# Kernel optimization log

Measured on AMD Instinct MI355X. Metric: run time of the kernel, lower is better.

Reference implementation:

```python
"""Two-layer hybrid decoder trunk (YOCO-style dual path).

Layer 0 (self path): block-diagonal S5 state-space mixer, Mamba-style widened with a SiLU gate.
Shared K/V: computed once from the residual stream after the last S5 layer (keys, values, forget gates).
Layer 1 (cross path): forgetting attention (FoX) whose queries come from the layer, K/V/forget gates shared.
Every sub-layer: adaLN (shift/scale/gate from conditioning c) around a pre-RMSNorm.

Inputs : x (BATCH, SEQ, D_MODEL) float32, c (BATCH, D_MODEL) float32, plus parameters.
Output : (BATCH, SEQ, D_MODEL).
"""
import math
import jax
import jax.numpy as jnp
from jax import lax

D_MODEL = 1024
BATCH = 8
SEQ = 2048
DEPTH = 2

N_A_LAYERS = DEPTH // 2
N_B_LAYERS = DEPTH - N_A_LAYERS
SSM_WIDTH = D_MODEL
GROUP = 16
N_GROUPS = SSM_WIDTH // GROUP
STATE = 64
DT_MIN = 1e-3
DT_MAX = 1e-1
N_HEADS = 16
HEAD_DIM = D_MODEL // N_HEADS
ATTN_WIDTH = N_HEADS * HEAD_DIM
Q_BLOCK = 128
EPS = 1e-6


def _rms(x, g):
    xf = x.astype(jnp.float32)
    y = xf * lax.rsqrt(jnp.mean(xf * xf, axis=-1, keepdims=True) + EPS)
    return (y * g.astype(jnp.float32)).astype(x.dtype)


def _modulation(c, w, b, n):
    m = jax.nn.silu(c) @ w + b
    return jnp.split(m[:, None, :], n, axis=-1)


def _cplx_combine(e1, e2):
    a1r, a1i, b1r, b1i = e1
    a2r, a2i, b2r, b2i = e2
    ar = a1r * a2r - a1i * a2i
    ai = a1r * a2i + a1i * a2r
    br = a2r * b1r - a2i * b1i + b2r
    bi = a2r * b1i + a2i * b1r + b2i
    return (ar, ai, br, bi)


def _s5_mixer(h, w_in, log_dt, A_re, A_im, B_re, B_im, C_re, C_im, D, w_glu, b_glu, w_out):
    bsz, L, _ = h.shape
    u, z = jnp.split(h @ w_in, 2, axis=-1)
    f32 = jnp.float32
    dt = jnp.exp(log_dt.astype(f32))[:, None]
    ar, ai = A_re.astype(f32), A_im.astype(f32)
    mag = jnp.exp(ar * dt)
    abar_r, abar_i = mag * jnp.cos(ai * dt), mag * jnp.sin(ai * dt)
    den = ar * ar + ai * ai
    nr = abar_r - 1.0
    coef_r = (nr * ar + abar_i * ai) / den
    coef_i = (abar_i * ar - nr * ai) / den
    br, bi = B_re.astype(f32), B_im.astype(f32)
    bb_r = coef_r[..., None] * br - coef_i[..., None] * bi
    bb_i = coef_r[..., None] * bi + coef_i[..., None] * br
    ug = u.astype(f32).reshape(bsz, L, N_GROUPS, GROUP)
    bu_r = jnp.einsum('blgc,gpc->blgp', ug, bb_r)
    bu_i = jnp.einsum('blgc,gpc->blgp', ug, bb_i)
    a_r = jnp.broadcast_to(abar_r[None, None], (1, L, N_GROUPS, STATE))
    a_i = jnp.broadcast_to(abar_i[None, None], (1, L, N_GROUPS, STATE))
    _, _, s_r, s_i = lax.associative_scan(_cplx_combine, (a_r, a_i, bu_r, bu_i), axis=1)
    y = (jnp.einsum('blgp,gcp->blgc', s_r, C_re.astype(f32))
         - jnp.einsum('blgp,gcp->blgc', s_i, C_im.astype(f32)))
    y = y.reshape(bsz, L, SSM_WIDTH) + D.astype(f32) * u.astype(f32)
    y = jax.nn.gelu(y)
    y = y * jax.nn.sigmoid(y @ w_glu.astype(f32) + b_glu.astype(f32))
    y = y * jax.nn.silu(z.astype(f32))
    return y.astype(h.dtype) @ w_out


def _head_rms(t, g):
    tf = t.astype(jnp.float32)
    return tf * lax.rsqrt(jnp.mean(tf * tf, axis=-1, keepdims=True) + EPS) * g.astype(jnp.float32)


def _shared_kv(x, c, g, mod_w, mod_b, kv_w, f_bias, k_norm_g):
    bsz, L, _ = x.shape
    shift, scale = _modulation(c, mod_w, mod_b, 2)
    h = _rms(x, g) * (1.0 + scale) + shift
    kvf = h @ kv_w
    k = kvf[..., :ATTN_WIDTH].reshape(bsz, L, N_HEADS, HEAD_DIM)
    v = kvf[..., ATTN_WIDTH:2 * ATTN_WIDTH].reshape(bsz, L, N_HEADS, HEAD_DIM)
    f_logit = kvf[..., 2 * ATTN_WIDTH:].astype(jnp.float32) + f_bias.astype(jnp.float32)
    k = _head_rms(k, k_norm_g)
    F = jnp.cumsum(jax.nn.log_sigmoid(f_logit), axis=1)
    return k, v, F


def _fox_mixer(h, k, v, F, w_in, q_norm_g, w_out):
    bsz, L, _ = h.shape
    nblk = L // Q_BLOCK
    q, z = jnp.split(h @ w_in, 2, axis=-1)
    q = _head_rms(q.reshape(bsz, L, N_HEADS, HEAD_DIM), q_norm_g) * (HEAD_DIM ** -0.5)
    qb = q.reshape(bsz, nblk, Q_BLOCK, N_HEADS, HEAD_DIM).transpose(1, 0, 3, 2, 4)
    fq = F.reshape(bsz, nblk, Q_BLOCK, N_HEADS).transpose(1, 0, 3, 2)
    kt = k.transpose(0, 2, 1, 3)
    vt = v.astype(jnp.float32).transpose(0, 2, 1, 3)
    fk = F.transpose(0, 2, 1)
    kpos = jnp.arange(L)

    def one_block(args):
        qi, fqi, i = args
        s = jnp.einsum('bhqd,bhkd->bhqk', qi, kt)
        s = s + fqi[..., None] - fk[:, :, None, :]
        qpos = i * Q_BLOCK + jnp.arange(Q_BLOCK)
        s = jnp.where(kpos[None, :] <= qpos[:, None], s, -jnp.inf)
        p = jax.nn.softmax(s, axis=-1)
        return jnp.einsum('bhqk,bhkd->bhqd', p, vt)

    o = lax.map(one_block, (qb, fq, jnp.arange(nblk)))
    o = o.transpose(1, 0, 3, 2, 4).reshape(bsz, L, ATTN_WIDTH)
    o = o * jax.nn.silu(z.astype(jnp.float32))
    return o.astype(h.dtype) @ w_out


def setup_inputs(seed: int = 0) -> dict:
    key = jax.random.key(seed)
    ks = iter(jax.random.split(key, 40))
    f32 = jnp.float32

    def nrm(shape, scale):
        return scale * jax.random.normal(next(ks), shape, f32)

    D, E, G, P, NA, NB = D_MODEL, SSM_WIDTH, N_GROUPS, STATE, N_A_LAYERS, N_B_LAYERS
    AW, H = ATTN_WIDTH, N_HEADS
    inp = {}
    inp['x'] = nrm((BATCH, SEQ, D), 1.0)
    inp['c'] = nrm((BATCH, D), 1.0)
    inp['a_norm_g'] = 1.0 + nrm((NA, D), 0.02)
    inp['a_mod_w'] = nrm((NA, D, 3 * D), 0.5 * D ** -0.5)
    inp['a_mod_b'] = nrm((NA, 3 * D), 0.02)
    inp['a_w_in'] = nrm((NA, D, 2 * E), D ** -0.5)
    inp['a_log_dt'] = jax.random.uniform(next(ks), (NA, G), f32, math.log(DT_MIN), math.log(DT_MAX))
    inp['a_A_re'] = -0.5 + nrm((NA, G, P), 0.01)
    inp['a_A_im'] = math.pi * jnp.broadcast_to(jnp.arange(P, dtype=f32), (NA, G, P)) + nrm((NA, G, P), 0.01)
    inp['a_B_re'] = nrm((NA, G, P, GROUP), (2 * GROUP) ** -0.5)
    inp['a_B_im'] = nrm((NA, G, P, GROUP), (2 * GROUP) ** -0.5)
    inp['a_C_re'] = nrm((NA, G, GROUP, P), 0.5)
    inp['a_C_im'] = nrm((NA, G, GROUP, P), 0.5)
    inp['a_D'] = nrm((NA, E), 1.0)
    inp['a_w_glu'] = nrm((NA, E, E), E ** -0.5)
    inp['a_b_glu'] = nrm((NA, E), 0.02)
    inp['a_w_out'] = nrm((NA, E, D), E ** -0.5)
    inp['kv_norm_g'] = 1.0 + nrm((D,), 0.02)
    inp['kv_mod_w'] = nrm((D, 2 * D), 0.5 * D ** -0.5)
    inp['kv_mod_b'] = nrm((2 * D,), 0.02)
    inp['kv_w'] = nrm((D, 2 * AW + H), D ** -0.5)
    inp['kv_f_bias'] = jax.random.uniform(next(ks), (H,), f32, 1.0, 4.0)
    inp['k_norm_g'] = 1.0 + nrm((HEAD_DIM,), 0.02)
    inp['b_norm_g'] = 1.0 + nrm((NB, D), 0.02)
    inp['b_mod_w'] = nrm((NB, D, 3 * D), 0.5 * D ** -0.5)
    inp['b_mod_b'] = nrm((NB, 3 * D), 0.02)
    inp['b_w_in'] = nrm((NB, D, 2 * AW), D ** -0.5)
    inp['q_norm_g'] = 1.0 + nrm((NB, HEAD_DIM), 0.02)
    inp['b_w_out'] = nrm((NB, AW, D), AW ** -0.5)
    return inp


def reference(x, c, a_norm_g, a_mod_w, a_mod_b, a_w_in, a_log_dt, a_A_re, a_A_im,
              a_B_re, a_B_im, a_C_re, a_C_im, a_D, a_w_glu, a_b_glu, a_w_out,
              kv_norm_g, kv_mod_w, kv_mod_b, kv_w, kv_f_bias, k_norm_g,
              b_norm_g, b_mod_w, b_mod_b, b_w_in, q_norm_g, b_w_out):
    k = v = F = None
    for layer in range(DEPTH):
        if layer < N_A_LAYERS:
            i = layer
            shift, scale, gate = _modulation(c, a_mod_w[i], a_mod_b[i], 3)
            h = _rms(x, a_norm_g[i]) * (1.0 + scale) + shift
            y = _s5_mixer(h, a_w_in[i], a_log_dt[i], a_A_re[i], a_A_im[i], a_B_re[i], a_B_im[i],
                          a_C_re[i], a_C_im[i], a_D[i], a_w_glu[i], a_b_glu[i], a_w_out[i])
            x = x + gate * y
        else:
            if layer == N_A_LAYERS:
                k, v, F = _shared_kv(x, c, kv_norm_g, kv_mod_w, kv_mod_b, kv_w, kv_f_bias, k_norm_g)
            j = layer - N_A_LAYERS
            shift, scale, gate = _modulation(c, b_mod_w[j], b_mod_b[j], 3)
            h = _rms(x, b_norm_g[j]) * (1.0 + scale) + shift
            y = _fox_mixer(h, k, v, F, b_w_in[j], q_norm_g[j], b_w_out[j])
            x = x + gate * y
    return x
```

## Files before the change

kernel.hip:

```cpp
#include <hip/hip_runtime.h>
#include <hip/hip_cooperative_groups.h>
#include <cstdio>
#include <cstdint>
namespace cg = cooperative_groups;
namespace pg8 {
#define PG8_LAS __attribute__((address_space(3)))
typedef unsigned short bf16_t;
typedef short bf16x8 __attribute__((ext_vector_type(8)));
typedef float f32x4 __attribute__((ext_vector_type(4)));
typedef unsigned u32x4 __attribute__((ext_vector_type(4)));
constexpr int BM = 256, BK = 64, HALF = 128, HTB = HALF * BK * 2  , STAGE_BYTES = 8 * HTB, NXCD = 8, WGM = 8;

__host__ __device__ __forceinline__ int lds_byte(int r, int c) { const int st = (r >> 4) * 2 + (c >> 5), rr = r & 15, cc = c & 31, ob = rr * 64 + cc * 2; return st * 1024 + (ob ^ (((ob >> 9) & 1) << 5)); }
__host__ __device__ __forceinline__ void stage_rc(int b, int& R, int& C) { const int st = b / 1024, sb = b % 1024, swz = sb ^ (((sb >> 9) & 1) << 5); R = (st >> 1) * 16 + swz / 64; C = (st & 1) * 32 + (swz % 64) / 2; }
__host__ __device__ __forceinline__ int perm32(int rho) { const int n = rho >> 4, i = rho & 15; return 8 * (i >> 2) + 4 * n + (i & 3); }

struct Unit { int pm, pn; };
struct Gemm { const bf16_t* A; const bf16_t* Bt; int M, N, K; };

struct StaticOrder {
    int nM, nN, nwg, G, c;
    __host__ __device__ void init(int M, int N, int G_, int c_) { nM = M / BM; nN = N / BM; nwg = nM * nN; G = G_; c = c_; }
    __host__ __device__ bool next(int i, Unit& u) const {
        const long L = (long)i * G + c; if (L >= nwg) return false;
        int wgid = (int)L; { const int q = nwg / NXCD, r = nwg % NXCD, xcd = wgid % NXCD, off = wgid / NXCD; wgid = (xcd < r ? xcd * (q + 1) : r * (q + 1) + (xcd - r) * q) + off; }
        const int nig = WGM * nN, gid = wgid / nig, fm = gid * WGM, gsz = (nM - fm) < WGM ? (nM - fm) : WGM;
        u.pm = fm + ((wgid % nig) % gsz); u.pn = (wgid % nig) / gsz; return true;
    }
    __device__ __forceinline__ void a_ready(const Unit&) const {}
    __device__ __forceinline__ void done(const Unit&) const {}
};

__device__ __forceinline__ unsigned cvt_pk_bf16(float lo, float hi) { unsigned r; asm volatile("v_cvt_pk_bf16_f32 %0, %1, %2" : "=v"(r) : "v"(lo), "v"(hi)); return r; }
typedef float f32x2 __attribute__((ext_vector_type(2)));
typedef unsigned u32x4e __attribute__((ext_vector_type(4)));
__device__ __forceinline__ float bf_lo(unsigned u) { return __uint_as_float(u << 16); }
__device__ __forceinline__ float bf_hi(unsigned u) { return __uint_as_float(u & 0xffff0000u); }
__device__ __forceinline__ float sigm(float x) { return __builtin_amdgcn_rcpf(1.0f + __builtin_amdgcn_exp2f(-1.4426950408889634f * x)); }
__device__ __forceinline__ u32x4e pack8(const f32x4& a, const f32x4& b) { u32x4e w; w.x = cvt_pk_bf16(a[0], a[1]); w.y = cvt_pk_bf16(a[2], a[3]); w.z = cvt_pk_bf16(b[0], b[1]); w.w = cvt_pk_bf16(b[2], b[3]); return w; }

struct EpiStore {
    static constexpr bool PERM = true, AFTER_DRAIN = false;
    bf16_t* O; int ldc;
    __device__ __forceinline__ void operator()(const f32x4 (&acc)[2][2][4][2], const Unit& u, int wr, int wc, int fr, int fq) const {
        const int row0 = u.pm * BM + wr * 64 + fr, colb = u.pn * BM + wc * 64 + 8 * fq;
#pragma unroll
        for (int ai = 0; ai < 2; ++ai)
#pragma unroll
            for (int m = 0; m < 4; ++m) { bf16_t* rowp = O + (size_t)(row0 + ai * HALF + m * 16) * ldc + colb;
#pragma unroll
                for (int bj = 0; bj < 2; ++bj) *(u32x4e*)(rowp + bj * 32) = pack8(acc[ai][bj][m][0], acc[ai][bj][m][1]); }
    }
};
struct EpiGlu {
    static constexpr bool PERM = true, AFTER_DRAIN = false;
    const bf16_t* Y1; const bf16_t* Z; const float* bias; bf16_t* O;
    __device__ __forceinline__ void operator()(const f32x4 (&acc)[2][2][4][2], const Unit& u, int wr, int wc, int fr, int fq) const {
        const int row0 = u.pm * BM + wr * 64 + fr, colb = u.pn * BM + wc * 64 + 8 * fq;
        f32x4 bv[2][2];
#pragma unroll
        for (int bj = 0; bj < 2; ++bj)
#pragma unroll
            for (int n = 0; n < 2; ++n) bv[bj][n] = *(const f32x4*)(bias + colb + bj * 32 + 4 * n);
#pragma unroll
        for (int ai = 0; ai < 2; ++ai)
#pragma unroll
            for (int m = 0; m < 4; ++m) { const size_t row = (size_t)(row0 + ai * HALF + m * 16);
#pragma unroll
                for (int bj = 0; bj < 2; ++bj) { const int col = colb + bj * 32;
                    const u32x4e yv = *(const u32x4e*)(Y1 + row * 1024 + col), zv = *(const u32x4e*)(Z + row * 2048 + col);
                    f32x4 o0, o1;
#pragma unroll
                    for (int k = 0; k < 2; ++k) { const float g0 = acc[ai][bj][m][0][2 * k] + bv[bj][0][2 * k], g1 = acc[ai][bj][m][0][2 * k + 1] + bv[bj][0][2 * k + 1];
                        const float z0 = bf_lo(zv[k]), z1 = bf_hi(zv[k]);
                        o0[2 * k] = bf_lo(yv[k]) * sigm(g0) * z0 * sigm(z0); o0[2 * k + 1] = bf_hi(yv[k]) * sigm(g1) * z1 * sigm(z1); }
#pragma unroll
                    for (int k = 0; k < 2; ++k) { const float g0 = acc[ai][bj][m][1][2 * k] + bv[bj][1][2 * k], g1 = acc[ai][bj][m][1][2 * k + 1] + bv[bj][1][2 * k + 1];
                        const float z0 = bf_lo(zv[2 + k]), z1 = bf_hi(zv[2 + k]);
                        o1[2 * k] = bf_lo(yv[2 + k]) * sigm(g0) * z0 * sigm(z0); o1[2 * k + 1] = bf_hi(yv[2 + k]) * sigm(g1) * z1 * sigm(z1); }
                    *(u32x4e*)(O + row * 1024 + col) = pack8(o0, o1); } }
    }
};
struct EpiRes {
    static constexpr bool PERM = true, AFTER_DRAIN = false;
    const float* X; const float* gate; float* OUT;
    __device__ __forceinline__ void operator()(const f32x4 (&acc)[2][2][4][2], const Unit& u, int wr, int wc, int fr, int fq) const {
        const int row0 = u.pm * BM + wr * 64 + fr, colb = u.pn * BM + wc * 64 + 8 * fq;
        const float* gp = gate + (size_t)(u.pm >> 3) * 1024 + colb;
        f32x4 gv[2][2];
#pragma unroll
        for (int bj = 0; bj < 2; ++bj)
#pragma unroll
            for (int n = 0; n < 2; ++n) gv[bj][n] = *(const f32x4*)(gp + bj * 32 + 4 * n);
#pragma unroll
        for (int ai = 0; ai < 2; ++ai)
#pragma unroll
            for (int m = 0; m < 4; ++m) { const size_t off = (size_t)(row0 + ai * HALF + m * 16) * 1024 + colb;
#pragma unroll
                for (int bj = 0; bj < 2; ++bj)
#pragma unroll
                    for (int n = 0; n < 2; ++n) { const f32x4 xv = *(const f32x4*)(X + off + bj * 32 + 4 * n);
                        *(f32x4*)(OUT + off + bj * 32 + 4 * n) = xv + gv[bj][n] * acc[ai][bj][m][n]; } }
    }
};
template <bool SILU> struct EpiHeadNorm {
    static constexpr bool PERM = true, AFTER_DRAIN = false;
    bf16_t* O0; bf16_t* O1; const float* g; float scale;
    __device__ __forceinline__ void operator()(const f32x4 (&acc)[2][2][4][2], const Unit& u, int wr, int wc, int fr, int fq) const {
        const int row0 = u.pm * BM + wr * 64 + fr;
        if (u.pn < 4) {
            const int colb = u.pn * BM + wc * 64 + 8 * fq;
            f32x4 gv[2][2];
#pragma unroll
            for (int bj = 0; bj < 2; ++bj)
#pragma unroll
                for (int n = 0; n < 2; ++n) gv[bj][n] = *(const f32x4*)(g + bj * 32 + 8 * fq + 4 * n) * scale;
#pragma unroll
            for (int ai = 0; ai < 2; ++ai)
#pragma unroll
                for (int m = 0; m < 4; ++m) { float s = 0.f;
#pragma unroll
                    for (int bj = 0; bj < 2; ++bj)
#pragma unroll
                        for (int n = 0; n < 2; ++n) { const f32x4 x = acc[ai][bj][m][n]; s += (x[0] * x[0] + x[1] * x[1]) + (x[2] * x[2] + x[3] * x[3]); }
                    s += __shfl_xor(s, 16); s += __shfl_xor(s, 32);
                    const float r = 1.0f / sqrtf(s * (1.0f / 64.0f) + 1e-6f);
                    bf16_t* rowp = O0 + (size_t)(row0 + ai * HALF + m * 16) * 1024 + colb;
#pragma unroll
                    for (int bj = 0; bj < 2; ++bj) *(u32x4e*)(rowp + bj * 32) = pack8(acc[ai][bj][m][0] * r * gv[bj][0], acc[ai][bj][m][1] * r * gv[bj][1]); }
        } else {
            const int colb = (u.pn - 4) * BM + wc * 64 + 8 * fq;
#pragma unroll
            for (int ai = 0; ai < 2; ++ai)
#pragma unroll
                for (int m = 0; m < 4; ++m) { bf16_t* rowp = O1 + (size_t)(row0 + ai * HALF + m * 16) * 1024 + colb;
#pragma unroll
                    for (int bj = 0; bj < 2; ++bj) { f32x4 a = acc[ai][bj][m][0], b = acc[ai][bj][m][1];
                        if (SILU) {
#pragma unroll
                            for (int k = 0; k < 4; ++k) { a[k] = a[k] * sigm(a[k]); b[k] = b[k] * sigm(b[k]); } }
                        *(u32x4e*)(rowp + bj * 32) = pack8(a, b); } }
        }
    }
};
template <class Epi, class Sched, bool ALIGN_EPI = false, bool SP2 = false>
__device__ __forceinline__ void gemm_phase(PG8_LAS unsigned char* lds, const Gemm g, const Sched& S, const Epi& E) {
    const int tid = threadIdx.x, wid = __builtin_amdgcn_readfirstlane(tid >> 6), lane = tid & 63, wr = wid >> 2, wc = wid & 3, fr = lane & 15, fq = lane >> 4;
    const int K = g.K, nt = K / BK;
    unsigned voffA[2], voffB[2];
#pragma unroll
    for (int i = 0; i < 2; ++i) { int R, C; stage_rc(tid * 16 + i * 8192, R, C); const int Rb = Epi::PERM ? ((R & ~31) + perm32(R & 31)) : R;
        voffA[i] = (unsigned)(R * K + C) * 2u; voffB[i] = (unsigned)(Rb * K + C) * 2u; }
    const size_t kstep = (size_t)(BK * 2);
    const size_t hstep = (size_t)HALF * K * 2;
    const size_t tstep = 2 * hstep;
    const unsigned ldsw = (unsigned)wid * 1024u;
    const int aoff = lds_byte(wr * 64 + fr, fq * 8), boff = lds_byte(wc * 32 + fr, fq * 8);
#define PG8_SA(b, h) (((b) * 2 + (h)) * HTB)
#define PG8_SB(b, h) ((4 + (b) * 2 + (h)) * HTB)
#define PG8_STAGE(bufoff, gbase, voff) do { _Pragma("unroll") for (int _i = 0; _i < 2; ++_i) \
        __builtin_amdgcn_global_load_lds((const unsigned*)((const char*)(gbase) + (voff)[_i]), (PG8_LAS unsigned*)(lds + (bufoff) + ldsw + _i * 8192), 16, 0, 0); } while (0)
#define PG8_LDA(dst, b, h) do { _Pragma("unroll") for (int m = 0; m < 4; ++m) _Pragma("unroll") for (int k = 0; k < 2; ++k) dst[m][k] = *(const PG8_LAS bf16x8*)(lds + PG8_SA(b, h) + aoff + m * 2048 + k * 1024); } while (0)
#define PG8_LDB(dst, b, h) do { _Pragma("unroll") for (int n = 0; n < 2; ++n) _Pragma("unroll") for (int k = 0; k < 2; ++k) dst[n][k] = *(const PG8_LAS bf16x8*)(lds + PG8_SB(b, h) + boff + n * 2048 + k * 1024); } while (0)
#define PG8_MMA(ai, bj, At, Bt) do { __builtin_amdgcn_s_setprio(1); _Pragma("unroll") for (int m = 0; m < 4; ++m) _Pragma("unroll") for (int n = 0; n < 2; ++n) _Pragma("unroll") for (int k = 0; k < 2; ++k) \
        acc[ai][bj][m][n] = __builtin_amdgcn_mfma_f32_16x16x32_bf16(Bt[n][k], At[m][k], acc[ai][bj][m][n], 0, 0, 0); __builtin_amdgcn_s_setprio(0); } while (0)
#define PG8_WAIT_V(n) asm volatile("s_waitcnt vmcnt(" #n ")" ::: "memory")
#define PG8_WAIT_L(n) asm volatile("s_waitcnt lgkmcnt(" #n ")" ::: "memory")
#define PG8_BAR __builtin_amdgcn_s_barrier()
#define PG8_SCHED __builtin_amdgcn_sched_barrier(0)
    Unit cur, nxt; int ui = 0;
    if (!S.next(0, cur)) return;
    f32x4 acc[2][2][4][2];
#pragma unroll
    for (int a = 0; a < 2; ++a)
#pragma unroll
        for (int b = 0; b < 2; ++b)
#pragma unroll
            for (int m = 0; m < 4; ++m)
#pragma unroll
                for (int n = 0; n < 2; ++n) acc[a][b][m][n] = (f32x4){0.f, 0.f, 0.f, 0.f};
    bf16x8 At[4][2], B0[2][2], B1[2][2];
    const char* cA = (const char*)g.A + (size_t)cur.pm * tstep; const char* cB = (const char*)g.Bt + (size_t)cur.pn * tstep;
    S.a_ready(cur);
    if constexpr (SP2) {
        PG8_STAGE(PG8_SB(0, 0), cB, voffB); PG8_STAGE(PG8_SB(0, 1), cB + hstep, voffB); PG8_STAGE(PG8_SA(0, 0), cA, voffA); PG8_STAGE(PG8_SA(0, 1), cA + hstep, voffA);
        if (wr == 1) PG8_BAR;
        PG8_WAIT_V(2); PG8_BAR;
        PG8_STAGE(PG8_SB(1, 0), cB + kstep, voffB); PG8_STAGE(PG8_SA(1, 0), cA + kstep, voffA); PG8_STAGE(PG8_SB(1, 1), cB + hstep + kstep, voffB);
        PG8_WAIT_V(6); PG8_BAR;
    } else {
        PG8_STAGE(PG8_SB(0, 0), cB, voffB); PG8_STAGE(PG8_SA(0, 0), cA, voffA); PG8_STAGE(PG8_SB(0, 1), cB + hstep, voffB); PG8_STAGE(PG8_SA(0, 1), cA + hstep, voffA);
        if (wr == 1) PG8_BAR;
        PG8_WAIT_V(4); PG8_BAR;
        PG8_STAGE(PG8_SB(1, 0), cB + kstep, voffB); PG8_STAGE(PG8_SA(1, 0), cA + kstep, voffA); PG8_STAGE(PG8_SB(1, 1), cB + hstep + kstep, voffB);
        PG8_WAIT_V(6); PG8_BAR;
    }
    for (;;) {
        const bool has_next = S.next(ui + 1, nxt);
        const char* nA = has_next ? (const char*)g.A + (size_t)nxt.pm * tstep : cA; const char* nB = has_next ? (const char*)g.Bt + (size_t)nxt.pn * tstep : cB;
        for (int t = 0; t < nt; t += 2) {
            const bool last = (t == nt - 2);
            const char* a1 = cA + (size_t)(t + 1) * kstep;
            const char* a2 = last ? nA : cA + (size_t)(t + 2) * kstep; const char* b2 = last ? nB : cB + (size_t)(t + 2) * kstep;
            const char* a3 = a2 + kstep; const char* b3 = b2 + kstep;
            if (last && has_next) S.a_ready(nxt);
            if constexpr (SP2) {
            PG8_LDB(B0, 0, 0); PG8_LDB(B1, 0, 1); PG8_SCHED; PG8_LDA(At, 0, 0); PG8_STAGE(PG8_SA(1, 1), a1 + hstep, voffA);
            PG8_WAIT_V(8); PG8_WAIT_L(0); PG8_BAR; PG8_MMA(0, 0, At, B0); PG8_MMA(0, 1, At, B1); PG8_BAR; PG8_SCHED;
            PG8_LDA(At, 0, 1); PG8_STAGE(PG8_SB(0, 0), b2, voffB); PG8_STAGE(PG8_SB(0, 1), b2 + hstep, voffB); PG8_STAGE(PG8_SA(0, 0), a2, voffA);
            PG8_WAIT_V(8); PG8_WAIT_L(0); PG8_BAR; PG8_MMA(1, 0, At, B0); PG8_MMA(1, 1, At, B1); PG8_BAR; PG8_SCHED;
            PG8_LDB(B0, 1, 0); PG8_LDB(B1, 1, 1); PG8_SCHED; PG8_LDA(At, 1, 0); PG8_STAGE(PG8_SA(0, 1), a2 + hstep, voffA);
            PG8_WAIT_V(8); PG8_WAIT_L(0); PG8_BAR; PG8_MMA(0, 0, At, B0); PG8_MMA(0, 1, At, B1); PG8_BAR; PG8_SCHED;
            PG8_LDA(At, 1, 1); PG8_STAGE(PG8_SB(1, 0), b3, voffB); PG8_STAGE(PG8_SB(1, 1), b3 + hstep, voffB); PG8_STAGE(PG8_SA(1, 0), a3, voffA);
            PG8_WAIT_V(8); PG8_WAIT_L(0); PG8_BAR; PG8_MMA(1, 0, At, B0); PG8_MMA(1, 1, At, B1); PG8_BAR; PG8_SCHED;
            } else {
            PG8_LDB(B0, 0, 0); PG8_SCHED; PG8_LDA(At, 0, 0); PG8_STAGE(PG8_SA(1, 1), a1 + hstep, voffA);
            PG8_WAIT_L(8); PG8_BAR; PG8_WAIT_L(0); PG8_MMA(0, 0, At, B0); PG8_BAR; PG8_SCHED;
            PG8_LDB(B1, 0, 1); PG8_STAGE(PG8_SB(0, 0), b2, voffB);
            PG8_BAR; PG8_WAIT_L(0); PG8_MMA(0, 1, At, B1); PG8_BAR;
            PG8_LDA(At, 0, 1); PG8_STAGE(PG8_SA(0, 0), a2, voffA);
            PG8_BAR; PG8_WAIT_L(0); PG8_MMA(1, 0, At, B0); PG8_BAR; PG8_SCHED;
            PG8_STAGE(PG8_SB(0, 1), b2 + hstep, voffB);
            PG8_WAIT_V(6); PG8_BAR; PG8_MMA(1, 1, At, B1); PG8_BAR;
            PG8_LDB(B0, 1, 0); PG8_SCHED; PG8_LDA(At, 1, 0); PG8_STAGE(PG8_SA(0, 1), a2 + hstep, voffA);
            PG8_WAIT_L(8); PG8_BAR; PG8_WAIT_L(0); PG8_MMA(0, 0, At, B0); PG8_BAR; PG8_SCHED;
            PG8_LDB(B1, 1, 1); PG8_STAGE(PG8_SB(1, 0), b3, voffB);
            PG8_BAR; PG8_WAIT_L(0); PG8_MMA(0, 1, At, B1); PG8_BAR;
            PG8_LDA(At, 1, 1); PG8_STAGE(PG8_SA(1, 0), a3, voffA);
            PG8_BAR; PG8_WAIT_L(0); PG8_MMA(1, 0, At, B0); PG8_BAR; PG8_SCHED;
            PG8_STAGE(PG8_SB(1, 1), b3 + hstep, voffB);
            PG8_WAIT_V(6); PG8_BAR; PG8_MMA(1, 1, At, B1); PG8_BAR;
            }
        }
        if constexpr (ALIGN_EPI) { if (wr == 0) PG8_BAR; }
        if constexpr (!Epi::AFTER_DRAIN) { E(acc, cur, wr, wc, fr, fq); S.done(cur); }
        if (!has_next) break;
#pragma unroll
        for (int a = 0; a < 2; ++a)
#pragma unroll
            for (int b = 0; b < 2; ++b)
#pragma unroll
                for (int m = 0; m < 4; ++m)
#pragma unroll
                    for (int n = 0; n < 2; ++n) acc[a][b][m][n] = (f32x4){0.f, 0.f, 0.f, 0.f};
        cur = nxt; cA = nA; cB = nB; ++ui;
        if constexpr (ALIGN_EPI) { if (wr == 1) PG8_BAR; }
    }
    PG8_WAIT_V(0);
    if constexpr (!ALIGN_EPI) { if (wr == 0) PG8_BAR; }
    PG8_BAR;
    if constexpr (Epi::AFTER_DRAIN) { E.fused(acc, cur, wr, wc, fr, fq, lds, wid, lane); S.done(cur); }
#undef PG8_SA
#undef PG8_SB
#undef PG8_STAGE
#undef PG8_LDA
#undef PG8_LDB
#undef PG8_MMA
#undef PG8_WAIT_V
#undef PG8_WAIT_L
#undef PG8_BAR
#undef PG8_SCHED
}
}
#include <hip/hip_bf16.h>
#include <cmath>
namespace attn_body {
using bf16=__hip_bfloat16;
using bf16x8=__attribute__((ext_vector_type(8)))short;
using s16x4=__attribute__((ext_vector_type(4)))short;
using f32x16=__attribute__((ext_vector_type(16)))float;
using u32x4=__attribute__((ext_vector_type(4)))unsigned;
constexpr int BATCH=8,NHEAD=16,SEQ=2048,D=64,DM=NHEAD*D;
constexpr int NW=8,QBLK=32,QB=QBLK*NW,KVBLK=64,NQB=SEQ/QB;
constexpr int ATTN_PITCH=DM, ATTN_UNIT_ROWS=QB;
__device__ __forceinline__ int crow(int r,int hi){return (r&3)+8*(r>>2)+4*hi;}
#define SBAR() __builtin_amdgcn_sched_barrier(0)
__device__ __forceinline__ void cmask(f32x16&p0,f32x16&p1,int jb,int qrel,int hi){
  const float NEG=-INFINITY; int d=qrel-(64*jb+4*hi); asm volatile("":"+v"(d));
  #pragma unroll
  for(int r=0;r<16;++r){const int c=(r&3)+8*(r>>2); if(c>d)p0[r]=NEG; if(c+32>d)p1[r]=NEG;}
}

constexpr int NSLOT=3, SLOTB=8192;
constexpr int LDS_K=0, LDS_V=NSLOT*SLOTB, LDS_WS=2*NSLOT*SLOTB, LDS_OST=LDS_WS+NW*64*4, LDS_FS=LDS_OST+NW*4096, LDS_SCAN=LDS_FS+SEQ*4, LDS_BYTES=LDS_SCAN+256; typedef float f32x4v __attribute__((ext_vector_type(4)));
constexpr float C2=0.125f*1.4426950408889634f;
__device__ __forceinline__ void glds16(const void*gsrc,unsigned lds_dst){unsigned keep;
  asm volatile("s_mov_b32 %0, m0\n\ts_mov_b32 m0, %2\n\ts_nop 0\n\tglobal_load_lds_dwordx4 %1, off\n\ts_mov_b32 m0, %0":"=&s"(keep):"v"(gsrc),"s"(lds_dst):"memory");}
__device__ __forceinline__ float max3f(float a,float b,float c){float r;asm("v_max3_f32 %0, %1, %2, %3":"=v"(r):"v"(a),"v"(b),"v"(c));return r;}
__device__ __forceinline__ float max2f(float a,float b){float r;asm("v_max_f32_e32 %0, %1, %2":"=v"(r):"v"(a),"v"(b));return r;}
__device__ __forceinline__ float fadd_s(float a,float b){float r;asm("v_add_f32_e32 %0, %1, %2":"=v"(r):"v"(a),"v"(b));return r;}
__device__ __forceinline__ float fsub_s(float a,float b){float r;asm("v_sub_f32_e32 %0, %1, %2":"=v"(r):"v"(a),"v"(b));return r;}
typedef float f32x2_t __attribute__((ext_vector_type(2))); typedef __bf16 bf16x2_t __attribute__((ext_vector_type(2)));
__device__ __forceinline__ unsigned cvtpk_s(float lo,float hi){f32x2_t v={lo,hi};bf16x2_t b=__builtin_convertvector(v,bf16x2_t);return __builtin_bit_cast(unsigned,b);}
#define WAIT_BAR(N) asm volatile("s_waitcnt vmcnt(" #N ") lgkmcnt(0)\n\ts_barrier":::"memory")

__device__ __forceinline__ void qkt(f32x16&p0,f32x16&p1,const char*Kslot,const bf16x8*qr,int r32,int hi){
  const char*kb=Kslot+hi*1024+r32*16;
  #pragma unroll
  for(int d0=0;d0<4;++d0){
    const bf16x8 b0=*reinterpret_cast<const bf16x8*>(kb+d0*2048);
    const bf16x8 b1=*reinterpret_cast<const bf16x8*>(kb+d0*2048+512);
    p0=__builtin_amdgcn_mfma_f32_32x32x16_bf16(b0,qr[d0],p0,0,0,0);p1=__builtin_amdgcn_mfma_f32_32x32x16_bf16(b1,qr[d0],p1,0,0,0);}
}
typedef __attribute__((address_space(3))) const char* lds_cptr;
typedef short v4i16_t __attribute__((ext_vector_type(4)));
__device__ __forceinline__ void kload8(bf16x8*kf,lds_cptr kp){
  kf[0]=*(const __attribute__((address_space(3))) bf16x8*)(kp);      kf[1]=*(const __attribute__((address_space(3))) bf16x8*)(kp+512);
  kf[2]=*(const __attribute__((address_space(3))) bf16x8*)(kp+2048); kf[3]=*(const __attribute__((address_space(3))) bf16x8*)(kp+2560);
  kf[4]=*(const __attribute__((address_space(3))) bf16x8*)(kp+4096); kf[5]=*(const __attribute__((address_space(3))) bf16x8*)(kp+4608);
  kf[6]=*(const __attribute__((address_space(3))) bf16x8*)(kp+6144); kf[7]=*(const __attribute__((address_space(3))) bf16x8*)(kp+6656);
}
__device__ __forceinline__ void kload2(bf16x8*kf,lds_cptr kp,int j){ kf[2*j]=*(const __attribute__((address_space(3))) bf16x8*)(kp+j*2048); kf[2*j+1]=*(const __attribute__((address_space(3))) bf16x8*)(kp+j*2048+512); }
__device__ __forceinline__ s16x4 vtr(lds_cptr p){ return __builtin_bit_cast(s16x4,__builtin_amdgcn_ds_read_tr16_b64_v4i16((__attribute__((address_space(3))) v4i16_t*)p)); }
__device__ __forceinline__ float rowmax(const f32x16&p0,const f32x16&p1){
  float a=max3f(p0[0],p0[1],p1[0]),b=max3f(p0[2],p0[3],p1[1]);a=max3f(a,p1[2],p1[3]);
  #pragma unroll
  for(int r=4;r<16;r+=4){a=max3f(a,p0[r],p0[r+1]);b=max3f(b,p0[r+2],p0[r+3]);a=max3f(a,p1[r],p1[r+1]);b=max3f(b,p1[r+2],p1[r+3]);}
  const float m=max2f(a,b);
  auto rr=__builtin_amdgcn_permlane32_swap(__float_as_uint(m),__float_as_uint(m),false,false);
  return max2f(__uint_as_float(rr[0]),__uint_as_float(rr[1]));
}
__device__ __forceinline__ void pv(f32x16*o,int vb,bf16x8 pa0,bf16x8 pa1,bf16x8 pa2,bf16x8 pa3){
  #pragma unroll
  for(int d0=0;d0<2;++d0){s16x4 lo[4],hi[4];
    #pragma unroll
    for(int ks=0;ks<4;++ks){
      asm volatile("ds_read_b64_tr_b16 %0,%1 offset:%c2":"=&v"(lo[ks]):"v"(vb),"i"(d0*4096+ks*1024):"memory");
      asm volatile("ds_read_b64_tr_b16 %0,%1 offset:%c2":"=&v"(hi[ks]):"v"(vb),"i"(d0*4096+ks*1024+512):"memory");}
    asm volatile("s_waitcnt lgkmcnt(0)":::"memory");SBAR();
    #define PK(k) (bf16x8){lo[k][0],lo[k][1],lo[k][2],lo[k][3],hi[k][0],hi[k][1],hi[k][2],hi[k][3]}
    o[d0]=__builtin_amdgcn_mfma_f32_32x32x16_bf16(pa0,PK(0),o[d0],0,0,0);
    o[d0]=__builtin_amdgcn_mfma_f32_32x32x16_bf16(pa1,PK(1),o[d0],0,0,0);
    o[d0]=__builtin_amdgcn_mfma_f32_32x32x16_bf16(pa2,PK(2),o[d0],0,0,0);
    o[d0]=__builtin_amdgcn_mfma_f32_32x32x16_bf16(pa3,PK(3),o[d0],0,0,0);
    #undef PK
  }
}

#ifndef ATTN_STORE16
#define ATTN_STORE16(p,v) (*(u32x4*)(p)=(v))
#endif
template<int THRL> __device__ __forceinline__ void attn_unit(int b,int h,int qb,const bf16*Q,const bf16*__restrict__ K,const bf16*__restrict__ V,bf16*O,const bf16*__restrict__ SZ,char*shm){
  const int tid=threadIdx.x,lane=tid&63,r32=lane&31,hi=lane>>5; const int wid=__builtin_amdgcn_readfirstlane(tid>>6);
  const long rowbase=(long)b*SEQ; const int q0=qb*QB;
  const bf16*Qw=Q+(rowbase+q0+wid*QBLK)*DM+h*D;
  const bf16*Kh=K+rowbase*DM+h*D,*Vh=V+rowbase*DM+h*D;
  const unsigned lds0=(unsigned)(uintptr_t)shm;
  float*wsf=(float*)(shm+LDS_WS)+wid*64;
  const bf16*ksrc=Kh+(long)lane*DM+wid*8;
  const bf16*vsrc=Vh+(long)(16*(wid&3)+(lane>>2))*DM+(wid>>2)*32+(lane&3)*8;
  const unsigned kdst=lds0+LDS_K+wid*1024, vdst=lds0+LDS_V+wid*1024;
  #define DMA_K(t,slot) glds16(ksrc+(long)(t)*KVBLK*DM,(unsigned)__builtin_amdgcn_readfirstlane(kdst+(slot)))
  #define DMA_V(t,slot) glds16(vsrc+(long)(t)*KVBLK*DM,(unsigned)__builtin_amdgcn_readfirstlane(vdst+(slot)))
  const int vb0=(int)(lds0+LDS_V)+((lane>>4)&1)*32+(lane&3)*8+(4*hi+((lane&15)>>2))*64;
  const char*Kbase=shm+LDS_K; bf16x8 kf[8];
  const lds_cptr shm3=(lds_cptr)shm; const lds_cptr kp0=shm3+LDS_K+hi*1024+r32*16; const lds_cptr vp0=shm3+LDS_V+((lane>>4)&1)*32+(lane&3)*8+(4*hi+((lane&15)>>2))*64;
  const int NT=(q0+QB)/KVBLK;
  DMA_K(0,0);DMA_V(0,0);DMA_K(1,SLOTB);
  bf16x8 qr[4];
  #pragma unroll
  for(int d0=0;d0<4;++d0)qr[d0]=*reinterpret_cast<const bf16x8*>(&Qw[(long)r32*DM+d0*16+hi*8]);
  float l_reg=0.f;f32x16 o[2];o[0]=f32x16{};o[1]=f32x16{};
  const int qrel=wid*QBLK+r32;
  const __attribute__((address_space(3))) float* Fs3=(const __attribute__((address_space(3))) float*)((lds_cptr)shm+LDS_FS);
  float fqm=Fs3[q0+qrel];
  #define BIAS(C0,C1,t) do{ const __attribute__((address_space(3))) f32x4v* fk_=(const __attribute__((address_space(3))) f32x4v*)(Fs3+(t)*64+4*hi); \
    _Pragma("unroll") for(int i_=0;i_<4;++i_){ const f32x4v a_=fk_[2*i_], b_=fk_[2*i_+8]; \
      _Pragma("unroll") for(int k_=0;k_<4;++k_){ C0[4*i_+k_]=fqm-a_[k_]; C1[4*i_+k_]=fqm-b_[k_]; } } }while(0)
  #define CMASK(P0,P1,t) do{int jb_=(t)-(NT-4); if(jb_>=0)cmask(P0,P1,jb_,qrel,hi);}while(0)
  bool resc=false;
  #define START(P0,P1) do{ const float rm=rowmax(P0,P1); resc=false; \
    { const float dl=rm; fqm=fsub_s(fqm,dl); \
      _Pragma("unroll") for(int r=0;r<16;++r){P0[r]=fsub_s(P0[r],dl);P1[r]=fsub_s(P1[r],dl);} } \
    _Pragma("unroll") for(int r=0;r<16;++r)P0[r]=__builtin_amdgcn_exp2f(P0[r]); }while(0)
  #define RESC() do{ if(resc){ asm volatile("s_waitcnt lgkmcnt(0)":::"memory"); \
      _Pragma("unroll") for(int d_=0;d_<2;++d_) _Pragma("unroll") for(int r=0;r<16;++r)o[d_][r]*=wsf[crow(r,hi)]; } }while(0)
  f32x16 pA0,pA1,pB0,pB1;
  int sl_prev=0,sl_cur=0,sl_next=SLOTB;
  #define ROT() do{sl_prev=sl_cur;sl_cur=sl_next;sl_next=(sl_next==(NSLOT-1)*SLOTB)?0:sl_next+SLOTB;}while(0)
  DMA_K(2,2*SLOTB);
  WAIT_BAR(3);
  BIAS(pA0,pA1,0); qkt(pA0,pA1,Kbase,qr,r32,hi);asm volatile("s_nop 15\n\ts_nop 7":"+v"(pA0),"+v"(pA1));CMASK(pA0,pA1,0);
  START(pA0,pA1);
  _Pragma("unroll") for(int r=0;r<16;++r)pA1[r]=__builtin_amdgcn_exp2f(pA1[r]);
  WAIT_BAR(0);
  DMA_K(3,0);DMA_V(1,SLOTB);
  ROT();
  kload8(kf,kp0+sl_cur);
  WAIT_BAR(2);
  s16x4 vlo[8],vhi[8]; u32x4 pw0,pw1,pw2,pw3;
  #define PKW(P,B) cvtpk_s(P[B],P[B+1])
  #define PAF(k) __builtin_bit_cast(bf16x8,pw##k)
  #define VFR(i) (bf16x8){vlo[i][0],vlo[i][1],vlo[i][2],vlo[i][3],vhi[i][0],vhi[i][1],vhi[i][2],vhi[i][3]}
  #define PIN(x) asm volatile("":"+v"(x))
  #define MX3(a,b,c) __builtin_fmaxf(__builtin_fmaxf((a),(b)),(c))
  #define GAPA(MF,A0,A1,A2,A3,W0,W1,PW) do{ MF; sacc+=A0; sacc+=A1; sacc+=A2; sacc+=A3; PIN(sacc); W0; W1; PIN(PW); SBAR(); }while(0)
  #define EX(v) __builtin_amdgcn_exp2f(v)
  #define GAPB(MF,X,B) do{ MF; X[B]=EX(X[B]); X[B+1]=EX(X[B+1]); X[B+2]=EX(X[B+2]); X[B+3]=EX(X[B+3]); PIN(X); SBAR(); }while(0)
  #define VRD(i) do{ vlo[i]=vtr(vp_+(((i)>>2)*4096+((i)&3)*1024)); vhi[i]=vtr(vp_+(((i)>>2)*4096+((i)&3)*1024+512)); }while(0)
  #define KRD(G,j) do{ if(G){ kload2(kf,kp0+sl_next,j); SBAR(); } }while(0)
  #define STEP(C0,C1,P0,P1,t,GK,GV,GL) do{ SBAR(); BIAS(C0,C1,t); SBAR(); \
    const lds_cptr vp_=vp0+sl_prev; \
    VRD(0); SBAR(); float sacc=(P0[0]+P0[1]); \
    GAPA(C0=__builtin_amdgcn_mfma_f32_32x32x16_bf16(kf[0],qr[0],C0,0,0,0), P0[2],P0[3],P0[4],P0[5],     pw0[0]=PKW(P0,0), pw0[1]=PKW(P0,2), pw0); \
    VRD(4); SBAR(); GAPA(C1=__builtin_amdgcn_mfma_f32_32x32x16_bf16(kf[1],qr[0],C1,0,0,0), P0[6],P0[7],P0[8],P0[9],     pw0[2]=PKW(P0,4), pw0[3]=PKW(P0,6), pw0); \
    VRD(1); SBAR(); GAPA(C0=__builtin_amdgcn_mfma_f32_32x32x16_bf16(kf[2],qr[1],C0,0,0,0),   P0[10],P0[11],P0[12],P0[13], pw1[0]=PKW(P0,8), pw1[1]=PKW(P0,10), pw1); \
    VRD(5); SBAR(); GAPA(C1=__builtin_amdgcn_mfma_f32_32x32x16_bf16(kf[3],qr[1],C1,0,0,0),   P0[14],P0[15],P1[0],P1[1],   pw1[2]=PKW(P0,12),pw1[3]=PKW(P0,14), pw1); \
    VRD(2); SBAR(); GAPA(C0=__builtin_amdgcn_mfma_f32_32x32x16_bf16(kf[4],qr[2],C0,0,0,0),   P1[2],P1[3],P1[4],P1[5],     pw2[0]=PKW(P1,0), pw2[1]=PKW(P1,2), pw2); \
    VRD(6); SBAR(); GAPA(C1=__builtin_amdgcn_mfma_f32_32x32x16_bf16(kf[5],qr[2],C1,0,0,0),   P1[6],P1[7],P1[8],P1[9],     pw2[2]=PKW(P1,4), pw2[3]=PKW(P1,6), pw2); \
    VRD(3); SBAR(); GAPA(C0=__builtin_amdgcn_mfma_f32_32x32x16_bf16(kf[6],qr[3],C0,0,0,0),   P1[10],P1[11],P1[12],P1[13], pw3[0]=PKW(P1,8), pw3[1]=PKW(P1,10), pw3); \
    VRD(7); SBAR(); GAPA(C1=__builtin_amdgcn_mfma_f32_32x32x16_bf16(kf[7],qr[3],C1,0,0,0),   P1[14],P1[15],0.f,0.f,       pw3[2]=PKW(P1,12),pw3[3]=PKW(P1,14), pw3); \
    l_reg+=sacc; \
    if(GK){DMA_K((t)+3,sl_cur);} if(GV){DMA_V((t)+1,sl_next);} \
    CMASK(C0,C1,t); \
    { float a=MX3(C0[0],C0[1],C1[0]),b=MX3(C0[2],C0[3],C1[1]); a=MX3(a,C1[2],C1[3]); \
      _Pragma("unroll") for(int r=4;r<16;r+=4){a=MX3(a,C0[r],C0[r+1]);b=MX3(b,C0[r+2],C0[r+3]);a=MX3(a,C1[r],C1[r+1]);b=MX3(b,C1[r+2],C1[r+3]);} \
      float rm=__builtin_fmaxf(a,b); { auto rr=__builtin_amdgcn_permlane32_swap(__float_as_uint(rm),__float_as_uint(rm),false,false); rm=__builtin_fmaxf(__uint_as_float(rr[0]),__uint_as_float(rr[1])); } \
      resc=false; \
      if(__builtin_expect(__any(rm>(float)THRL),0)){ const float dl=__builtin_fmaxf(rm,0.f); fqm-=dl; \
        _Pragma("unroll") for(int r=0;r<16;++r){C0[r]-=dl;C1[r]-=dl;} \
        const float f=__builtin_amdgcn_exp2f(-dl); l_reg*=f; if(hi==0)wsf[r32]=f; resc=true; } } \
    SBAR(); \
    GAPB(o[0]=__builtin_amdgcn_mfma_f32_32x32x16_bf16(PAF(0),VFR(0),o[0],0,0,0), C0,0); \
    GAPB(o[1]=__builtin_amdgcn_mfma_f32_32x32x16_bf16(PAF(0),VFR(4),o[1],0,0,0), C0,4); \
    KRD(GL,0); GAPB(o[0]=__builtin_amdgcn_mfma_f32_32x32x16_bf16(PAF(1),VFR(1),o[0],0,0,0), C0,8); \
    KRD(GL,1); GAPB(o[1]=__builtin_amdgcn_mfma_f32_32x32x16_bf16(PAF(1),VFR(5),o[1],0,0,0), C0,12); \
    KRD(GL,2); GAPB(o[0]=__builtin_amdgcn_mfma_f32_32x32x16_bf16(PAF(2),VFR(2),o[0],0,0,0), C1,0); \
    KRD(GL,3); GAPB(o[1]=__builtin_amdgcn_mfma_f32_32x32x16_bf16(PAF(2),VFR(6),o[1],0,0,0), C1,4); \
    GAPB(o[0]=__builtin_amdgcn_mfma_f32_32x32x16_bf16(PAF(3),VFR(3),o[0],0,0,0), C1,8); \
    GAPB(o[1]=__builtin_amdgcn_mfma_f32_32x32x16_bf16(PAF(3),VFR(7),o[1],0,0,0), C1,12); \
    }while(0)
  int t=1;
  #undef CMASK
  #define CMASK(P0,P1,t) do{}while(0)
  for(;t+5<NT;t+=2){
    STEP(pB0,pB1,pA0,pA1,t,true,true,true);     WAIT_BAR(2); RESC(); ROT();
    STEP(pA0,pA1,pB0,pB1,t+1,true,true,true);   WAIT_BAR(2); RESC(); ROT();
  }
  #undef CMASK
  #define CMASK(P0,P1,t) do{int jb_=(t)-(NT-4); if(jb_>=0)cmask(P0,P1,jb_,qrel,hi);}while(0)
  #define ENDW(tt) do{ if((tt)+3<NT){WAIT_BAR(2);} else if((tt)+2<NT){WAIT_BAR(1);} else {WAIT_BAR(0);} }while(0)
  for(;t+1<NT;t+=2){
    STEP(pB0,pB1,pA0,pA1,t,(t+3<NT),(t+1<NT),(t+1<NT));       ENDW(t);   RESC(); ROT();
    STEP(pA0,pA1,pB0,pB1,t+1,(t+4<NT),(t+2<NT),(t+2<NT));     ENDW(t+1); RESC(); ROT();
  }
  STEP(pB0,pB1,pA0,pA1,NT-1,false,false,false); RESC();
  { float sacc=pB0[0]+pB0[1]; _Pragma("unroll") for(int r=2;r<16;++r)sacc+=pB0[r]; _Pragma("unroll") for(int r=0;r<16;++r)sacc+=pB1[r]; l_reg+=sacc;
    pw0=(u32x4){PKW(pB0,0),PKW(pB0,2),PKW(pB0,4),PKW(pB0,6)};pw1=(u32x4){PKW(pB0,8),PKW(pB0,10),PKW(pB0,12),PKW(pB0,14)};pw2=(u32x4){PKW(pB1,0),PKW(pB1,2),PKW(pB1,4),PKW(pB1,6)};pw3=(u32x4){PKW(pB1,8),PKW(pB1,10),PKW(pB1,12),PKW(pB1,14)};
    SBAR(); pv(o,vb0+sl_cur,PAF(0),PAF(1),PAF(2),PAF(3)); }
  #undef PKW
  #undef PAF
  #undef VFR
  #undef PIN
  #undef MX3
  #undef GAPA
  #undef GAPB
  #undef EX
  #undef VRD
  #undef KRD
  #undef STEP
  #undef ENDW
  {auto rr=__builtin_amdgcn_permlane32_swap(__float_as_uint(l_reg),__float_as_uint(l_reg),false,false);l_reg=__uint_as_float(rr[0])+__uint_as_float(rr[1]);}
  if(hi==0)wsf[32+r32]=l_reg;asm volatile("s_waitcnt lgkmcnt(0)":::"memory");
  float rli[16];
  #pragma unroll
  for(int r=0;r<16;++r)rli[r]=__builtin_amdgcn_rcpf(wsf[32+crow(r,hi)]);
  bf16*Ow=O+(rowbase+q0+wid*QBLK)*DM+h*D;
  { bf16*stg=(bf16*)(shm+LDS_OST)+wid*2048;
    #pragma unroll
    for(int r=0;r<16;++r){const int orow=crow(r,hi);
      #pragma unroll
      for(int d0=0;d0<2;++d0)stg[orow*64+d0*32+r32]=__float2bfloat16(o[d0][r]*rli[r]);}
    asm volatile("s_waitcnt lgkmcnt(0)":::"memory");
    const bf16*SZw=SZ+(rowbase+q0+wid*QBLK)*DM+h*D;
    #pragma unroll
    for(int i=0;i<4;++i){const int row=i*8+(lane>>3),ch=lane&7; const u32x4 v=*(const u32x4*)(stg+row*64+ch*8); const u32x4 g=*(const u32x4*)(SZw+(long)row*DM+ch*8); u32x4 w;
      #pragma unroll
      for(int k=0;k<4;++k){ const float a0=__uint_as_float(v[k]<<16)*__uint_as_float(g[k]<<16), a1=__uint_as_float(v[k]&0xffff0000u)*__uint_as_float(g[k]&0xffff0000u); w[k]=cvtpk_s(a0,a1); }
      ATTN_STORE16(Ow+(long)row*DM+ch*8,w);} }
  asm volatile("s_waitcnt lgkmcnt(0)\n\ts_barrier":::"memory");
  #undef DMA_K
  #undef DMA_V
  #undef CMASK
  #undef START
  #undef RESC
  #undef ROT
  #undef BIAS
}
constexpr int ATTN_LDS_BYTES=LDS_BYTES;
struct AttnTensors { const bf16* Q; const bf16* K; const bf16* V; bf16* O; const bf16* SZ; const float* LF; };
template<int THRL=8> __device__ __forceinline__ void attn_phase(char*lds,const AttnTensors&T,int vcu,int G){
  #pragma unroll 1
  for(int task=vcu;task<BATCH*NHEAD*2;task+=G){
    int tid=threadIdx.x; asm volatile("":"+v"(tid)); const int lane=tid&63,wid=tid>>6;
    const int bh=task>>1,s=task&1,b=bh/NHEAD,h=bh%NHEAD;
    { __attribute__((address_space(3))) float* Fs=(__attribute__((address_space(3))) float*)((lds_cptr)lds+LDS_FS);
      __attribute__((address_space(3))) float* WT=(__attribute__((address_space(3))) float*)((lds_cptr)lds+LDS_SCAN);
      const float* lf=T.LF+((long)b*SEQ+4*tid)*NHEAD+h;
      const float v0=lf[0],v1=lf[NHEAD],v2=lf[2*NHEAD],v3=lf[3*NHEAD];
      const float p1=v0+v1,p2=p1+v2,p3=p2+v3; float x=p3;
      #pragma unroll
      for(int off=1;off<64;off<<=1){const float y=__shfl_up(x,off); if(lane>=off)x+=y;}
      if(lane==63)WT[wid]=x;
      __syncthreads();
      float offs=0.f;
      #pragma unroll
      for(int w=0;w<NW;++w){const float tv=WT[w]; if(w<wid)offs+=tv;}
      const float ex=x-p3+offs; const float L2E=1.4426950408889634f;
      f32x4v o4; o4[0]=(ex+v0)*L2E; o4[1]=(ex+p1)*L2E; o4[2]=(ex+p2)*L2E; o4[3]=(ex+p3)*L2E;
      *(__attribute__((address_space(3))) f32x4v*)(Fs+4*tid)=o4;
      __syncthreads(); }
    #pragma unroll 1
    for(int i=0;i<4;++i){ const int qb=(i==0)?7-s:(i==1)?s:(i==2)?4+s:3-s;
      attn_unit<THRL>(b,h,qb,T.Q,T.K,T.V,T.O,T.SZ,lds); }
  }
}
#undef SBAR
#undef WAIT_BAR
}
#define GAS __attribute__((address_space(1)))
#define LAS __attribute__((address_space(3)))
typedef unsigned short bf16u;
typedef unsigned v4u __attribute__((ext_vector_type(4)));
typedef float f32x4 __attribute__((ext_vector_type(4)));
typedef float f32x16 __attribute__((ext_vector_type(16)));
typedef short bf16x8 __attribute__((ext_vector_type(8)));
#define LDS_WAIT() asm volatile("s_waitcnt lgkmcnt(0)" ::: "memory")

constexpr int NWAVES = 8;
constexpr int BATCH = 8, SEQ = 2048, D = 1024, M = BATCH * SEQ, NG = 64, NST = 64, NH = 16;
constexpr float EPS = 1e-6f;
constexpr float C2 = 0.125f * 1.4426950408889634f;

constexpr size_t MiB = 1u << 20;
constexpr size_t WS_W_IN_A = 0 * MiB, WS_W_GLU = 4 * MiB, WS_W_OUT_A = 6 * MiB, WS_W_KV = 8 * MiB, WS_W_IN_B = 12 * MiB, WS_W_OUT_B = 16 * MiB;
constexpr size_t WS_W_F = 18 * MiB;
constexpr size_t WS_MODP = 19 * MiB;
constexpr size_t WS_GATE = 21 * MiB;
constexpr size_t WS_ABAR = 21 * MiB + 128 * 1024, WS_AL = WS_ABAR + 32 * 1024, WS_BFRAG = WS_AL + 32 * 1024, WS_CFRAG = WS_BFRAG + 256 * 1024;
constexpr size_t WS_CTL = 21 * MiB + 768 * 1024, CTL_ZERO_BYTES = 16384;
constexpr size_t WS_E = 22 * MiB;
constexpr size_t WS_UZ = 24 * MiB;
constexpr size_t WS_K = 24 * MiB, WS_V = 56 * MiB;
constexpr size_t WS_R2 = 88 * MiB;
constexpr size_t WS_R3 = 120 * MiB;
constexpr size_t WS_QO = 152 * MiB, WS_SZ = 184 * MiB;
constexpr size_t WS_LF = 216 * MiB;
constexpr size_t WS_END = 217 * MiB;
constexpr int LDS_BYTES = 147456;

__device__ __forceinline__ unsigned f2bf(float f) { unsigned u = __builtin_bit_cast(unsigned, f); return (u + 0x7fffu + ((u >> 16) & 1u)) >> 16; }
__device__ __forceinline__ unsigned pk2(float lo, float hi) { return f2bf(lo) | (f2bf(hi) << 16); }
__device__ __forceinline__ float wave_sum(float v) {
#pragma unroll
    for (int o = 1; o < 64; o <<= 1) v += __shfl_xor(v, o);
    return v;
}
__host__ __device__ __forceinline__ int phys_row(int n) { const int q = n & 255; return (n - q) + 128 * ((q >> 5) & 1) + 32 * (q >> 6) + (q & 31); }

struct Args { const float* in[29]; float* out; unsigned char* ws; };

__device__ __forceinline__ void p0_transpose_item(const float* W, int ldw, int K, int N, bf16u* WT, LAS float* scr, int item, int lane) {
    const int nblk = N / 32, kb = item / nblk, nb = item % nblk, k0 = 64 * kb, n0 = 32 * nb;
#pragma unroll 8
    for (int i = 0; i < 32; ++i) { const int kk = 2 * i + (lane >> 5); scr[kk * 33 + (lane & 31)] = W[(size_t)(k0 + kk) * ldw + n0 + (lane & 31)]; }
    LDS_WAIT(); asm volatile("" ::: "memory");
    const int c = lane & 7; const int pr0 = phys_row(n0);
#pragma unroll
    for (int j = 0; j < 4; ++j) { const int n = (lane >> 3) + 8 * j; const LAS float* s = scr + (8 * c) * 33 + n;
        v4u o; o.x = pk2(s[0 * 33], s[1 * 33]); o.y = pk2(s[2 * 33], s[3 * 33]); o.z = pk2(s[4 * 33], s[5 * 33]); o.w = pk2(s[6 * 33], s[7 * 33]);
        *(v4u*)(WT + (size_t)(pr0 + n) * K + k0 + 8 * c) = o; }
    LDS_WAIT(); asm volatile("" ::: "memory");
}

__device__ __forceinline__ void sincos_d(double x, double& s, double& c) {
    const double kq = rint(x * 0.63661977236758134308), r = fma(-kq, 1.57079632679489661923, x) - kq * 6.123233995736766e-17, r2 = r * r;
    double sp = -7.6471637318198165e-13; sp = fma(sp, r2, 1.6059043836821613e-10); sp = fma(sp, r2, -2.5052108385441720e-08); sp = fma(sp, r2, 2.7557319223985893e-06);
    sp = fma(sp, r2, -1.9841269841269841e-04); sp = fma(sp, r2, 8.3333333333333332e-03); sp = fma(sp, r2, -1.6666666666666666e-01); sp = fma(sp * r2, r, r);
    double cp = 4.7794773323873853e-14; cp = fma(cp, r2, -1.1470745597729725e-11); cp = fma(cp, r2, 2.0876756987868100e-09); cp = fma(cp, r2, -2.7557319223985888e-07);
    cp = fma(cp, r2, 2.4801587301587302e-05); cp = fma(cp, r2, -1.3888888888888889e-03); cp = fma(cp, r2, 4.1666666666666664e-02); cp = fma(cp, r2, -0.5); cp = fma(cp, r2, 1.0);
    const int q = ((int)kq) & 3;
    s = (q == 0) ? sp : (q == 1) ? cp : (q == 2) ? -sp : -cp;
    c = (q == 0) ? cp : (q == 1) ? -sp : (q == 2) ? -cp : sp;
}

#define XB_TMO      128
#define XB_XCNT(j)  (256  + 64 * (j))
#define XB_XSUB(j)  (1280 + 64 * (j))
#define XB_XGEN(j)  (2304 + 64 * (j))
#define XB_TOP      3328
#define XB_TOPGEN   3392
#define XCD_BAR_WORDS 3456
#define XB_SPIN_CAP (1u << 18)

__device__ __forceinline__ unsigned xb_ld(unsigned* p)              { return __hip_atomic_load(p, __ATOMIC_RELAXED, __HIP_MEMORY_SCOPE_AGENT); }
__device__ __forceinline__ unsigned xb_add(unsigned* p, unsigned v) { return __hip_atomic_fetch_add(p, v, __ATOMIC_RELAXED, __HIP_MEMORY_SCOPE_AGENT); }
__device__ __forceinline__ unsigned xb_xcc_id() { return (unsigned)__builtin_amdgcn_s_getreg((3 << 11) | 20) & 0xFu; }
#define XB_SPIN(cond, bar) do { unsigned _sp = 0; while (cond) { __builtin_amdgcn_s_sleep(1); \
    if ((++_sp & 255u) == 0u) { if (xb_ld(&(bar)[XB_TMO])) break; if (_sp > XB_SPIN_CAP) { atomicAdd(&(bar)[XB_TMO], 1u); break; } } } } while (0)

struct XcdBarrier {
    unsigned* bar; unsigned x;
    volatile LAS unsigned* st;
};

__device__ __forceinline__ XcdBarrier xcd_barrier_post(unsigned* bar, volatile LAS unsigned* st) {
    XcdBarrier b; b.bar = bar; b.x = xb_xcc_id(); b.st = st;
    if (threadIdx.x == 0) (void)xb_add(&bar[XB_XCNT(b.x)], 1u);
    return b;
}
__device__ __forceinline__ void xcd_barrier_complete(unsigned* bar, unsigned x, unsigned& nloc, unsigned& nx) {
    const unsigned G = gridDim.x * gridDim.y * gridDim.z;
    unsigned sum, cnt, mine, sp = 0u;
    for (;;) {
        sum = 0u; cnt = 0u; mine = 0u;
#pragma unroll
        for (unsigned j = 0; j < 16; ++j) { const unsigned c = xb_ld(&bar[XB_XCNT(j)]); sum += c; cnt += (c > 0u) ? 1u : 0u; mine = (j == x) ? c : mine; }
        if (sum == G) break;
        __builtin_amdgcn_s_sleep(1);
        if ((++sp & 255u) == 0u) { if (xb_ld(&bar[XB_TMO])) break; if (sp > XB_SPIN_CAP) { atomicAdd(&bar[XB_TMO], 1u); break; } }
    }
    nloc = mine > 0u ? mine : 1u; nx = cnt > 0u ? cnt : 1u;
}

__device__ __forceinline__ void xcd_barrier(const XcdBarrier& b) {
    asm volatile("s_waitcnt vmcnt(0)" ::: "memory");
    __syncthreads();
    if (threadIdx.x == 0) {
        unsigned* bar = b.bar;
        __builtin_amdgcn_s_waitcnt(0);
        unsigned nloc = b.st[0], nx = b.st[1];
        if (nloc == 0u) { xcd_barrier_complete(bar, b.x, nloc, nx); b.st[0] = nloc; b.st[1] = nx; }
        const unsigned old = xb_add(&bar[XB_XSUB(b.x)], 1u);
        const unsigned gen = old / nloc;
        if (old + 1u == (gen + 1u) * nloc) {
            __builtin_amdgcn_fence(__ATOMIC_RELEASE, "agent");
            asm volatile("s_waitcnt vmcnt(0)" ::: "memory");
            const unsigned og = xb_add(&bar[XB_TOP], 1u);
            const unsigned tg = og / nx;
            if (og + 1u == (tg + 1u) * nx) xb_add(&bar[XB_TOPGEN], 1u);
            else XB_SPIN(xb_ld(&bar[XB_TOPGEN]) == tg, bar);
            __builtin_amdgcn_fence(__ATOMIC_ACQUIRE, "agent");
            xb_add(&bar[XB_XGEN(b.x)], 1u);
            asm volatile("s_waitcnt vmcnt(0)" ::: "memory");
        } else {
            XB_SPIN(xb_ld(&bar[XB_XGEN(b.x)]) == gen, bar);
            __builtin_amdgcn_fence(__ATOMIC_ACQUIRE, "agent");
            asm volatile("s_waitcnt vmcnt(0)" ::: "memory");
        }
    }
    __syncthreads();
}
#ifndef PH_MASK
#define PH_MASK 0x3ff
#endif
__device__ __forceinline__ float sigm_f(float x) { return __builtin_amdgcn_rcpf(1.0f + __builtin_amdgcn_exp2f(-1.4426950408889634f * x)); }
__device__ __forceinline__ float gelu_tanh(float y) { const float t = 1.5957691216057308f * (y + 0.044715f * y * y * y); return y * sigm_f(t); }
__device__ __forceinline__ int crow16(int r, int hi) { return (r & 3) + 8 * (r >> 2) + 4 * hi; }

template <int NOUT> __device__ __forceinline__ void norm_rows(const float* X, int v, int wave, int lane, const LAS float* GS0, const LAS float* SH0, bf16u* O0, const LAS float* GS1, const LAS float* SH1, bf16u* O1) {
    f32x4 gs0[4], sh0[4], gs1[4], sh1[4];
#pragma unroll
    for (int j = 0; j < 4; ++j) { gs0[j] = *(const LAS f32x4*)(GS0 + 256 * j + 4 * lane); sh0[j] = *(const LAS f32x4*)(SH0 + 256 * j + 4 * lane);
        if (NOUT == 2) { gs1[j] = *(const LAS f32x4*)(GS1 + 256 * j + 4 * lane); sh1[j] = *(const LAS f32x4*)(SH1 + 256 * j + 4 * lane); } }
#pragma unroll 2
    for (int i = 0; i < 8; ++i) { const size_t row = (size_t)(64 * v + 8 * wave + i);
        const f32x4* xr = (const f32x4*)(X + row * D) + lane;
        f32x4 x[4]; float s = 0.f;
#pragma unroll
        for (int j = 0; j < 4; ++j) { x[j] = xr[64 * j]; s += (x[j].x * x[j].x + x[j].y * x[j].y) + (x[j].z * x[j].z + x[j].w * x[j].w); }
        const float r = 1.0f / sqrtf(wave_sum(s) * (1.0f / D) + EPS);
        unsigned long long* o0 = (unsigned long long*)(O0 + row * D) + lane;
#pragma unroll
        for (int j = 0; j < 4; ++j) { const f32x4 h = x[j] * r * gs0[j] + sh0[j]; o0[64 * j] = (unsigned long long)pk2(h.x, h.y) | ((unsigned long long)pk2(h.z, h.w) << 32); }
        if (NOUT == 2) { unsigned long long* o1 = (unsigned long long*)(O1 + row * D) + lane;
#pragma unroll
            for (int j = 0; j < 4; ++j) { const f32x4 h = x[j] * r * gs1[j] + sh1[j]; o1[64 * j] = (unsigned long long)pk2(h.x, h.y) | ((unsigned long long)pk2(h.z, h.w) << 32); } }
    }
}
__device__ __forceinline__ void mod_vectors(const float* MODP, const float* bias, const float* g, int b, int cbase, LAS float* GS, LAS float* SH, int tid) {
    for (int k = tid; k < D; k += NWAVES * 64) { float sh = bias[k], sc = bias[D + k];
#pragma unroll
        for (int ks = 0; ks < 8; ++ks) { const float* p = MODP + (size_t)(ks * 8 + b) * 8192 + cbase + k; sh += p[0]; sc += p[D]; }
        GS[k] = g[k] * (1.0f + sc); SH[k] = sh; }
}

template <int PASS> __device__ __forceinline__ void s5_scan(LAS unsigned char* lds, const bf16u* UZ, bf16u* Y1, const float2* ABAR, const float2* AL, const bf16u* BFRAG, const bf16u* CFRAG, float4* E, const float* Dvec, int gw, int NGW, int wave, int lane) {
    LAS unsigned char* Sl = lds + wave * 8704;
    const int j = lane & 31, hi = lane >> 5;
    for (int task = gw; task < 2048; task += NGW) {
        const int seg = task & 7, g = (task >> 3) & 63, bp = task >> 9;
        const float2 a0 = ABAR[g * 64 + j], a1 = ABAR[g * 64 + 32 + j];
        bf16x8 bfr[4], cfr[4];
#pragma unroll
        for (int c = 0; c < 4; ++c) bfr[c] = *(const bf16x8*)(BFRAG + ((size_t)(g * 4 + c) * 64 + lane) * 8);
        if (PASS == 1) {
#pragma unroll
            for (int c = 0; c < 4; ++c) cfr[c] = *(const bf16x8*)(CFRAG + ((size_t)(g * 4 + c) * 64 + lane) * 8); }
        const int seqA = (j >> 2) & 1, timeA = (j & 3) + 4 * (j >> 3);
        const bf16u* ap = UZ + ((size_t)((bp + 4 * seqA) * SEQ + seg * 256 + timeA)) * 2048 + g * 16 + 8 * hi;
        float s0r = 0.f, s0i = 0.f, s1r = 0.f, s1i = 0.f;
        if (PASS == 1) { const float2 l0 = AL[g * 64 + j], l1 = AL[g * 64 + 32 + j];
            for (int k = 0; k < seg; ++k) { const float4 e = E[((size_t)((bp * 64 + g) * 8 + k)) * 64 + lane];
                const float n0r = l0.x * s0r - l0.y * s0i + e.x, n0i = l0.x * s0i + l0.y * s0r + e.y; s0r = n0r; s0i = n0i;
                const float n1r = l1.x * s1r - l1.y * s1i + e.z, n1i = l1.x * s1i + l1.y * s1r + e.w; s1r = n1r; s1i = n1i; } }
        const float dv = (PASS == 1) ? Dvec[g * 16 + (lane & 15)] : 0.f;
        bf16x8 a_next = *(const bf16x8*)ap;
#pragma unroll 1
        for (int tile = 0; tile < 16; ++tile) {
            const bf16x8 a = a_next; if (tile < 15) a_next = *(const bf16x8*)(ap + (size_t)(tile + 1) * 16 * 2048);
            f32x16 acc[4];
#pragma unroll
            for (int c = 0; c < 4; ++c) { f32x16 z = {}; acc[c] = __builtin_amdgcn_mfma_f32_32x32x16_bf16(a, bfr[c], z, 0, 0, 0); }
#pragma unroll
            for (int r = 0; r < 16; ++r) {
                const float n0r = a0.x * s0r - a0.y * s0i + acc[0][r], n0i = a0.x * s0i + a0.y * s0r + acc[1][r]; s0r = n0r; s0i = n0i; acc[0][r] = n0r; acc[1][r] = n0i;
                const float n1r = a1.x * s1r - a1.y * s1i + acc[2][r], n1i = a1.x * s1i + a1.y * s1r + acc[3][r]; s1r = n1r; s1i = n1i; acc[2][r] = n1r; acc[3][r] = n1i; }
            if (PASS == 1) {
#pragma unroll
                for (int r = 0; r < 16; ++r) { const int row = crow16(r, hi);
                    *(LAS unsigned*)(Sl + row * 272 + 4 * j) = pg8::cvt_pk_bf16(acc[0][r], acc[1][r]);
                    *(LAS unsigned*)(Sl + row * 272 + 128 + 4 * j) = pg8::cvt_pk_bf16(acc[2][r], acc[3][r]); }
                LDS_WAIT();
                f32x4 Y[2] = {{0.f, 0.f, 0.f, 0.f}, {0.f, 0.f, 0.f, 0.f}};
#pragma unroll
                for (int mt = 0; mt < 2; ++mt)
#pragma unroll
                    for (int ks = 0; ks < 4; ++ks) { const bf16x8 af = *(const LAS bf16x8*)(Sl + (16 * mt + (lane & 15)) * 272 + (32 * ks + 8 * (lane >> 4)) * 2);
                        Y[mt] = __builtin_amdgcn_mfma_f32_16x16x32_bf16(af, cfr[ks], Y[mt], 0, 0, 0); }
                LDS_WAIT();
                const int ch = lane & 15, lq = lane >> 4;
#pragma unroll
                for (int mt = 0; mt < 2; ++mt)
#pragma unroll
                    for (int q = 0; q < 4; ++q) { const int time = q + 8 * mt + 4 * (lq >> 1), bb = bp + 4 * (lq & 1);
                        const size_t tok = (size_t)bb * SEQ + seg * 256 + tile * 16 + time;
                        const float uval = __uint_as_float((unsigned)UZ[tok * 2048 + g * 16 + ch] << 16);
                        const float y = gelu_tanh(Y[mt][q] + dv * uval);
                        Y1[tok * D + g * 16 + ch] = (bf16u)f2bf(y); }
            }
        }
        if (PASS == 0) E[((size_t)((bp * 64 + g) * 8 + seg)) * 64 + lane] = make_float4(s0r, s0i, s1r, s1i);
    }
}

__global__ void __launch_bounds__(NWAVES * 64, 2) fwd_mega(Args args) {
    extern __shared__ __attribute__((aligned(16))) unsigned char lds_raw[];
    cg::grid_group grid = cg::this_grid();
    LAS unsigned char* lds = (LAS unsigned char*)lds_raw;
    const int tid = threadIdx.x, lane = tid & 63, wave = __builtin_amdgcn_readfirstlane(tid >> 6);
    const int G = gridDim.x, bx = blockIdx.x;
    const int vcu = (G % 8 == 0) ? (bx % 8) * (G / 8) + bx / 8 : bx;
    const int gw = vcu * NWAVES + wave, NGW = G * NWAVES;
    unsigned char* ws = args.ws;
    const float* x = args.in[0]; const float* cnd = args.in[1];
    bf16u* W_IN_A = (bf16u*)(ws + WS_W_IN_A); bf16u* W_GLU = (bf16u*)(ws + WS_W_GLU); bf16u* W_OUT_A = (bf16u*)(ws + WS_W_OUT_A);
    bf16u* W_KV = (bf16u*)(ws + WS_W_KV); bf16u* W_IN_B = (bf16u*)(ws + WS_W_IN_B); bf16u* W_OUT_B = (bf16u*)(ws + WS_W_OUT_B); bf16u* W_F = (bf16u*)(ws + WS_W_F);
    float* MODP = (float*)(ws + WS_MODP); float* GATE = (float*)(ws + WS_GATE);
    float2* ABAR = (float2*)(ws + WS_ABAR); float2* AL = (float2*)(ws + WS_AL); bf16u* BFRAG = (bf16u*)(ws + WS_BFRAG); bf16u* CFRAG = (bf16u*)(ws + WS_CFRAG);
    float4* E = (float4*)(ws + WS_E);
    bf16u* UZ = (bf16u*)(ws + WS_UZ); bf16u* KB = (bf16u*)(ws + WS_K); bf16u* VB = (bf16u*)(ws + WS_V);
    bf16u* R2 = (bf16u*)(ws + WS_R2); bf16u* R3 = (bf16u*)(ws + WS_R3); bf16u* QO = (bf16u*)(ws + WS_QO); bf16u* SZ = (bf16u*)(ws + WS_SZ);
    float* LF = (float*)(ws + WS_LF);
    float* out = args.out;
    volatile LAS unsigned* MISC = (volatile LAS unsigned*)(lds + 131072 + 320);
    if (tid < 32) MISC[tid] = 0u;
    __syncthreads();
    XcdBarrier bar = xcd_barrier_post((unsigned*)(ws + WS_CTL), MISC + 8);
    if (args.ws == nullptr) grid.sync();
#define GRID_BAR() xcd_barrier(bar)

#if (PH_MASK >> 0) & 1
    {
        LAS float* SC = (LAS float*)(lds + 73728);
        for (int idx = tid; idx < 8 * D; idx += NWAVES * 64) { const int b = idx >> 10, k = idx & 1023; const float cv = cnd[idx]; SC[k * 8 + b] = cv * sigm_f(cv); }
        __syncthreads();
        LAS float* scr = (LAS float*)(lds + wave * 8704);
        constexpr int I_2048 = (D / 64) * (2048 / 32), I_1024 = (D / 64) * (1024 / 32);
        constexpr int NT_ITEMS = 3 * I_2048 + 3 * I_1024, NITEMS = NT_ITEMS + 1024;
        for (int it = gw; it < NITEMS; it += NGW) {
            int r = it;
            if (r < NT_ITEMS) {
                if (r < I_2048) { p0_transpose_item(args.in[5], 2048, D, 2048, W_IN_A, scr, r, lane); continue; } r -= I_2048;
                if (r < I_2048) { p0_transpose_item(args.in[20], 2064, D, 2048, W_KV, scr, r, lane); continue; } r -= I_2048;
                if (r < I_2048) { p0_transpose_item(args.in[26], 2048, D, 2048, W_IN_B, scr, r, lane); continue; } r -= I_2048;
                if (r < I_1024) { p0_transpose_item(args.in[14], 1024, D, 1024, W_GLU, scr, r, lane); continue; } r -= I_1024;
                if (r < I_1024) { p0_transpose_item(args.in[16], 1024, D, 1024, W_OUT_A, scr, r, lane); continue; } r -= I_1024;
                p0_transpose_item(args.in[28], 1024, D, 1024, W_OUT_B, scr, r, lane); continue;
            }
            r -= NT_ITEMS;
            const int col = (r >> 3) * 64 + lane, ks = r & 7;
            const float* W; int ldw, cc;
            if (col < 3072) { W = args.in[3]; ldw = 3072; cc = col; } else if (col < 5120) { W = args.in[18]; ldw = 2048; cc = col - 3072; } else { W = args.in[24]; ldw = 3072; cc = col - 5120; }
            float acc8[8] = {0.f, 0.f, 0.f, 0.f, 0.f, 0.f, 0.f, 0.f};
            const float* wp = W + (size_t)(ks * 128) * ldw + cc;
#pragma unroll 8
            for (int k = 0; k < 128; ++k) { const float w = wp[(size_t)k * ldw];
                const f32x4 s0 = *(const LAS f32x4*)(SC + (ks * 128 + k) * 8), s1 = *(const LAS f32x4*)(SC + (ks * 128 + k) * 8 + 4);
                acc8[0] += s0.x * w; acc8[1] += s0.y * w; acc8[2] += s0.z * w; acc8[3] += s0.w * w; acc8[4] += s1.x * w; acc8[5] += s1.y * w; acc8[6] += s1.z * w; acc8[7] += s1.w * w; }
#pragma unroll
            for (int b = 0; b < 8; ++b) MODP[(size_t)(ks * 8 + b) * 8192 + col] = acc8[b];
        }
        const int gtid = vcu * (NWAVES * 64) + tid, NGT = G * NWAVES * 64;
        for (int idx = gtid; idx < 16 * D; idx += NGT) { const int jf = idx >> 10, k = idx & 1023; W_F[idx] = (bf16u)f2bf(args.in[20][(size_t)k * 2064 + 2048 + jf]); }
        for (int idx = gtid; idx < NG * NST; idx += NGT) {
            const int g = idx >> 6, p = idx & 63;
            const double dt = exp((double)args.in[6][g]), ar = (double)args.in[7][idx], ai = (double)args.in[8][idx];
            const double mag = exp(ar * dt); double sn, cs; sincos_d(ai * dt, sn, cs);
            const double abr = mag * cs, abi = mag * sn, den = ar * ar + ai * ai, nr = abr - 1.0;
            const double cr = (nr * ar + abi * ai) / den, ci = (abi * ar - nr * ai) / den;
            ABAR[idx] = make_float2((float)abr, (float)abi);
            double pr = abr, pi = abi;
#pragma unroll 1
            for (int q = 0; q < 8; ++q) { const double t = pr * pr - pi * pi; pi = 2.0 * pr * pi; pr = t; }
            AL[idx] = make_float2((float)pr, (float)pi);
            const float* Bre = args.in[9] + (size_t)idx * 16; const float* Bim = args.in[10] + (size_t)idx * 16;
            const int c0 = (p >> 5) * 2;
#pragma unroll 1
            for (int ch = 0; ch < 16; ++ch) { const double br = Bre[ch], bi = Bim[ch]; const double bbr = cr * br - ci * bi, bbi = cr * bi + ci * br;
                const int l = (ch >> 3) * 32 + (p & 31), jj = ch & 7;
                BFRAG[((size_t)(g * 4 + c0) * 64 + l) * 8 + jj] = (bf16u)f2bf((float)bbr); BFRAG[((size_t)(g * 4 + c0 + 1) * 64 + l) * 8 + jj] = (bf16u)f2bf((float)bbi); }
#pragma unroll 1
            for (int ch = 0; ch < 16; ++ch) { const float cre = args.in[11][(size_t)(g * 16 + ch) * 64 + p], cim = args.in[12][(size_t)(g * 16 + ch) * 64 + p];
#pragma unroll
                for (int ri = 0; ri < 2; ++ri) { const int kap = 2 * p + ri, ks2 = kap >> 5, l = ((kap & 31) >> 3) * 16 + ch, jj = kap & 7;
                    CFRAG[((size_t)(g * 4 + ks2) * 64 + l) * 8 + jj] = (bf16u)f2bf(ri == 0 ? cre : -cim); } }
        }
    }
#endif
    GRID_BAR();

#if (PH_MASK >> 1) & 1
    {
        if (tid < 64) { const int idx = vcu * 64 + tid; if (idx < 2 * 8 * D) { const int which = idx >> 13, b = (idx >> 10) & 7, n = idx & 1023;
                const int col = which == 0 ? 2048 + n : 5120 + 2048 + n; float s = which == 0 ? args.in[4][2048 + n] : args.in[25][2048 + n];
#pragma unroll
                for (int ks = 0; ks < 8; ++ks) s += MODP[(size_t)(ks * 8 + b) * 8192 + col];
                GATE[idx] = s; } }
        LAS float* GS = (LAS float*)lds; LAS float* SH = GS + D;
        for (int v = vcu; v < M / 64; v += G) {
            __syncthreads();
            mod_vectors(MODP, args.in[4], args.in[2], v >> 5, 0, GS, SH, tid);
            __syncthreads();
            norm_rows<1>(x, v, wave, lane, GS, SH, R2, GS, SH, R2);
        }
    }
#endif
    GRID_BAR();

#if (PH_MASK >> 2) & 1
    { pg8::Gemm g{R2, W_IN_A, M, 2048, D}; pg8::StaticOrder S; S.init(M, 2048, G, bx); pg8::EpiStore Ep{UZ, 2048};
      pg8::gemm_phase<pg8::EpiStore, pg8::StaticOrder, true, true>(lds, g, S, Ep); }
#endif
    GRID_BAR();

#if (PH_MASK >> 3) & 1
    s5_scan<0>(lds, UZ, R2, ABAR, AL, BFRAG, CFRAG, E, args.in[13], gw, NGW, wave, lane);
#endif
    GRID_BAR();
    s5_scan<1>(lds, UZ, R2, ABAR, AL, BFRAG, CFRAG, E, args.in[13], gw, NGW, wave, lane);
    GRID_BAR();

#if (PH_MASK >> 4) & 1
    { pg8::Gemm g{R2, W_GLU, M, 1024, D}; pg8::StaticOrder S; S.init(M, 1024, G, bx); pg8::EpiGlu Ep{R2, UZ + 1024, args.in[15], R3};
      pg8::gemm_phase<pg8::EpiGlu, pg8::StaticOrder, true, true>(lds, g, S, Ep); }
#endif
    GRID_BAR();

#if (PH_MASK >> 5) & 1
    { pg8::Gemm g{R3, W_OUT_A, M, 1024, D}; pg8::StaticOrder S; S.init(M, 1024, G, bx); pg8::EpiRes Ep{x, GATE, out};
      pg8::gemm_phase<pg8::EpiRes, pg8::StaticOrder, true, true>(lds, g, S, Ep); }
#endif
    GRID_BAR();

#if (PH_MASK >> 6) & 1
    {
        LAS float* GS0 = (LAS float*)lds; LAS float* SH0 = GS0 + D; LAS float* GS1 = SH0 + D; LAS float* SH1 = GS1 + D;
        for (int v = vcu; v < M / 64; v += G) {
            __syncthreads();
            mod_vectors(MODP, args.in[19], args.in[17], v >> 5, 3072, GS0, SH0, tid);
            mod_vectors(MODP, args.in[25], args.in[23], v >> 5, 5120, GS1, SH1, tid);
            __syncthreads();
            norm_rows<2>(out, v, wave, lane, GS0, SH0, R2, GS1, SH1, R3);
        }
    }
#endif
    GRID_BAR();

#if (PH_MASK >> 7) & 1
    {
        for (int t = gw; t < M / 16; t += NGW) {
            f32x4 acc = {0.f, 0.f, 0.f, 0.f};
            const bf16u* ap = R2 + (size_t)(16 * t + (lane & 15)) * D + 8 * (lane >> 4); const bf16u* bp = W_F + (size_t)(lane & 15) * D + 8 * (lane >> 4);
#pragma unroll 8
            for (int ks = 0; ks < 32; ++ks) acc = __builtin_amdgcn_mfma_f32_16x16x32_bf16(*(const bf16x8*)(ap + ks * 32), *(const bf16x8*)(bp + ks * 32), acc, 0, 0, 0);
            const float fb = args.in[21][lane & 15];
#pragma unroll
            for (int r = 0; r < 4; ++r) { const float xl = acc[r] + fb; const float ls = fminf(xl, 0.f) - log1pf(__expf(-fabsf(xl)));
                LF[(size_t)(16 * t + 4 * (lane >> 4) + r) * NH + (lane & 15)] = ls; }
        }
        { pg8::Gemm g{R2, W_KV, M, 2048, D}; pg8::StaticOrder S; S.init(M, 2048, G, bx); pg8::EpiHeadNorm<false> Ep{KB, VB, args.in[22], 1.0f};
          pg8::gemm_phase<pg8::EpiHeadNorm<false>, pg8::StaticOrder, true, true>(lds, g, S, Ep); }
        { pg8::Gemm g{R3, W_IN_B, M, 2048, D}; pg8::StaticOrder S; S.init(M, 2048, G, bx); pg8::EpiHeadNorm<true> Ep{QO, SZ, args.in[27], C2};
          pg8::gemm_phase<pg8::EpiHeadNorm<true>, pg8::StaticOrder, true, true>(lds, g, S, Ep); }
    }
#endif
    GRID_BAR();

#if (PH_MASK >> 8) & 1
    { const attn_body::AttnTensors AT{(const attn_body::bf16*)QO, (const attn_body::bf16*)KB, (const attn_body::bf16*)VB, (attn_body::bf16*)QO, (const attn_body::bf16*)SZ, LF};
      attn_body::attn_phase<8>((char*)lds_raw, AT, vcu, G); }
#endif
    GRID_BAR();

#if (PH_MASK >> 9) & 1
    { pg8::Gemm g{QO, W_OUT_B, M, 1024, D}; pg8::StaticOrder S; S.init(M, 1024, G, bx); pg8::EpiRes Ep{out, GATE + 8 * D, out};
      pg8::gemm_phase<pg8::EpiRes, pg8::StaticOrder, true, true>(lds, g, S, Ep); }
#endif
}

extern "C" void kernel_launch(void* const* d_in, const int* in_sizes, int n_in, void* d_out, int out_size, void* d_ws, size_t ws_size, hipStream_t stream) {
    static int grid = 0;
    if (grid == 0) {
        if (n_in != 29 || out_size != M * D || ws_size < WS_END) { fprintf(stderr, "kernel_launch: unexpected problem (n_in %d out %d ws %zu)\n", n_in, out_size, ws_size); grid = -1; return; }
        int dev = 0, cus = 0, per_cu = 0;
        (void)hipGetDevice(&dev); (void)hipDeviceGetAttribute(&cus, hipDeviceAttributeMultiprocessorCount, dev);
        if (hipFuncSetAttribute((const void*)fwd_mega, hipFuncAttributeMaxDynamicSharedMemorySize, LDS_BYTES) != hipSuccess) { fprintf(stderr, "kernel_launch: hipFuncSetAttribute failed\n"); grid = -1; return; }
        if (hipOccupancyMaxActiveBlocksPerMultiprocessor(&per_cu, (const void*)fwd_mega, NWAVES * 64, LDS_BYTES) != hipSuccess || per_cu < 1) { fprintf(stderr, "kernel_launch: occupancy query says %d\n", per_cu); per_cu = 1; }
        (void)hipGetLastError();
        grid = cus > 0 ? cus : 256;
    }
    if (grid < 0) return;
    if (hipMemsetAsync((char*)d_ws + WS_CTL, 0, CTL_ZERO_BYTES, stream) != hipSuccess) { fprintf(stderr, "kernel_launch: memset failed\n"); return; }
    Args a{};
    for (int i = 0; i < 29; ++i) a.in[i] = (const float*)d_in[i];
    a.out = (float*)d_out; a.ws = (unsigned char*)d_ws;
    void* kargs[] = {&a};
    const hipError_t e = hipLaunchCooperativeKernel((const void*)fwd_mega, dim3(grid), dim3(NWAVES * 64), kargs, LDS_BYTES, stream);
    if (e != hipSuccess) fprintf(stderr, "cooperative launch failed: %s (grid %d)\n", hipGetErrorString(e), grid);
}
```

Baseline: 705.3 us.

## Prefetch epilogue loads, fuse S5 scan passes per block, remap CUs by XCD

The GLU and residual GEMM epilogues now keep a rotating buffer of six prefetched row loads, so global reads overlap the math. The S5 scan is restructured so each workgroup handles one (batch, group) block. Its eight waves each take a sequence segment, and the per-segment carry states are passed through LDS instead of global memory with a grid barrier between the two passes. Virtual CU ids are remapped by XCD rank for GEMM tile scheduling, the modulation reduction goes from 8 to 16 split-K partials, and the MODP buffer is relocated in the workspace. Debug-style REP_LOOP and PHASE_WS macros are added, and the extra LDS use and register pressure from the prefetch buffers are the main risks.

```diff
diff --git a/kernel.hip b/kernel.hip
--- a/kernel.hip
+++ b/kernel.hip
@@ -56,35 +56,41 @@
     static constexpr bool PERM = true, AFTER_DRAIN = false;
     const bf16_t* Y1; const bf16_t* Z; const float* bias; bf16_t* O;
     __device__ __forceinline__ void operator()(const f32x4 (&acc)[2][2][4][2], const Unit& u, int wr, int wc, int fr, int fq) const {
+        constexpr int PD = 6;
         const int row0 = u.pm * BM + wr * 64 + fr, colb = u.pn * BM + wc * 64 + 8 * fq;
         f32x4 bv[2][2];
 #pragma unroll
         for (int bj = 0; bj < 2; ++bj)
 #pragma unroll
             for (int n = 0; n < 2; ++n) bv[bj][n] = *(const f32x4*)(bias + colb + bj * 32 + 4 * n);
-#pragma unroll
-        for (int ai = 0; ai < 2; ++ai)
-#pragma unroll
-            for (int m = 0; m < 4; ++m) { const size_t row = (size_t)(row0 + ai * HALF + m * 16);
-#pragma unroll
-                for (int bj = 0; bj < 2; ++bj) { const int col = colb + bj * 32;
-                    const u32x4e yv = *(const u32x4e*)(Y1 + row * 1024 + col), zv = *(const u32x4e*)(Z + row * 2048 + col);
-                    f32x4 o0, o1;
-#pragma unroll
-                    for (int k = 0; k < 2; ++k) { const float g0 = acc[ai][bj][m][0][2 * k] + bv[bj][0][2 * k], g1 = acc[ai][bj][m][0][2 * k + 1] + bv[bj][0][2 * k + 1];
-                        const float z0 = bf_lo(zv[k]), z1 = bf_hi(zv[k]);
-                        o0[2 * k] = bf_lo(yv[k]) * sigm(g0) * z0 * sigm(z0); o0[2 * k + 1] = bf_hi(yv[k]) * sigm(g1) * z1 * sigm(z1); }
-#pragma unroll
-                    for (int k = 0; k < 2; ++k) { const float g0 = acc[ai][bj][m][1][2 * k] + bv[bj][1][2 * k], g1 = acc[ai][bj][m][1][2 * k + 1] + bv[bj][1][2 * k + 1];
-                        const float z0 = bf_lo(zv[2 + k]), z1 = bf_hi(zv[2 + k]);
-                        o1[2 * k] = bf_lo(yv[2 + k]) * sigm(g0) * z0 * sigm(z0); o1[2 * k + 1] = bf_hi(yv[2 + k]) * sigm(g1) * z1 * sigm(z1); }
-                    *(u32x4e*)(O + row * 1024 + col) = pack8(o0, o1); } }
+        u32x4e yb[PD], zb[PD];
+#define EG_ROW(it) ((size_t)(row0 + ((it) >> 3) * HALF + (((it) >> 1) & 3) * 16))
+#define EG_COL(it) (colb + ((it) & 1) * 32)
+#pragma unroll
+        for (int it = 0; it < PD; ++it) { yb[it] = *(const u32x4e*)(Y1 + EG_ROW(it) * 1024 + EG_COL(it)); zb[it] = *(const u32x4e*)(Z + EG_ROW(it) * 2048 + EG_COL(it)); }
+#pragma unroll
+        for (int it = 0; it < 16; ++it) { const int ai = it >> 3, m = (it >> 1) & 3, bj = it & 1;
+            const u32x4e yv = yb[it % PD], zv = zb[it % PD];
+            if (it + PD < 16) { yb[it % PD] = *(const u32x4e*)(Y1 + EG_ROW(it + PD) * 1024 + EG_COL(it + PD)); zb[it % PD] = *(const u32x4e*)(Z + EG_ROW(it + PD) * 2048 + EG_COL(it + PD)); }
+            asm volatile("" ::: "memory");
+            f32x4 o0, o1;
+#pragma unroll
+            for (int k = 0; k < 2; ++k) { const float g0 = acc[ai][bj][m][0][2 * k] + bv[bj][0][2 * k], g1 = acc[ai][bj][m][0][2 * k + 1] + bv[bj][0][2 * k + 1];
+                const float z0 = bf_lo(zv[k]), z1 = bf_hi(zv[k]);
+                o0[2 * k] = bf_lo(yv[k]) * sigm(g0) * z0 * sigm(z0); o0[2 * k + 1] = bf_hi(yv[k]) * sigm(g1) * z1 * sigm(z1); }
+#pragma unroll
+            for (int k = 0; k < 2; ++k) { const float g0 = acc[ai][bj][m][1][2 * k] + bv[bj][1][2 * k], g1 = acc[ai][bj][m][1][2 * k + 1] + bv[bj][1][2 * k + 1];
+                const float z0 = bf_lo(zv[2 + k]), z1 = bf_hi(zv[2 + k]);
+                o1[2 * k] = bf_lo(yv[2 + k]) * sigm(g0) * z0 * sigm(z0); o1[2 * k + 1] = bf_hi(yv[2 + k]) * sigm(g1) * z1 * sigm(z1); }
+            *(u32x4e*)(O + EG_ROW(it) * 1024 + EG_COL(it)) = pack8(o0, o1);
+            asm volatile("" ::: "memory"); }
     }
 };
 struct EpiRes {
     static constexpr bool PERM = true, AFTER_DRAIN = false;
     const float* X; const float* gate; float* OUT;
     __device__ __forceinline__ void operator()(const f32x4 (&acc)[2][2][4][2], const Unit& u, int wr, int wc, int fr, int fq) const {
+        constexpr int PD = 6;
         const int row0 = u.pm * BM + wr * 64 + fr, colb = u.pn * BM + wc * 64 + 8 * fq;
         const float* gp = gate + (size_t)(u.pm >> 3) * 1024 + colb;
         f32x4 gv[2][2];
@@ -92,15 +98,19 @@
         for (int bj = 0; bj < 2; ++bj)
 #pragma unroll
             for (int n = 0; n < 2; ++n) gv[bj][n] = *(const f32x4*)(gp + bj * 32 + 4 * n);
-#pragma unroll
-        for (int ai = 0; ai < 2; ++ai)
-#pragma unroll
-            for (int m = 0; m < 4; ++m) { const size_t off = (size_t)(row0 + ai * HALF + m * 16) * 1024 + colb;
-#pragma unroll
-                for (int bj = 0; bj < 2; ++bj)
-#pragma unroll
-                    for (int n = 0; n < 2; ++n) { const f32x4 xv = *(const f32x4*)(X + off + bj * 32 + 4 * n);
-                        *(f32x4*)(OUT + off + bj * 32 + 4 * n) = xv + gv[bj][n] * acc[ai][bj][m][n]; } }
+        f32x4 xb[PD][2];
+#pragma unroll
+        for (int it = 0; it < PD; ++it) { const float* p = X + EG_ROW(it) * 1024 + EG_COL(it); xb[it][0] = *(const f32x4*)p; xb[it][1] = *(const f32x4*)(p + 4); }
+#pragma unroll
+        for (int it = 0; it < 16; ++it) { const int ai = it >> 3, m = (it >> 1) & 3, bj = it & 1;
+            const f32x4 x0 = xb[it % PD][0], x1 = xb[it % PD][1];
+            if (it + PD < 16) { const float* p = X + EG_ROW(it + PD) * 1024 + EG_COL(it + PD); xb[it % PD][0] = *(const f32x4*)p; xb[it % PD][1] = *(const f32x4*)(p + 4); }
+            asm volatile("" ::: "memory");
+            float* q = OUT + EG_ROW(it) * 1024 + EG_COL(it);
+            *(f32x4*)q = x0 + gv[bj][0] * acc[ai][bj][m][0]; *(f32x4*)(q + 4) = x1 + gv[bj][1] * acc[ai][bj][m][1];
+            asm volatile("" ::: "memory"); }
+#undef EG_ROW
+#undef EG_COL
     }
 };
 template <bool SILU> struct EpiHeadNorm {
@@ -145,7 +155,8 @@
 };
 template <class Epi, class Sched, bool ALIGN_EPI = false, bool SP2 = false>
 __device__ __forceinline__ void gemm_phase(PG8_LAS unsigned char* lds, const Gemm g, const Sched& S, const Epi& E) {
-    const int tid = threadIdx.x, wid = __builtin_amdgcn_readfirstlane(tid >> 6), lane = tid & 63, wr = wid >> 2, wc = wid & 3, fr = lane & 15, fq = lane >> 4;
+    int tid_ = threadIdx.x; asm volatile("" : "+v"(tid_));
+    const int tid = tid_, wid = __builtin_amdgcn_readfirstlane(tid >> 6), lane = tid & 63, wr = wid >> 2, wc = wid & 3, fr = lane & 15, fq = lane >> 4;
     const int K = g.K, nt = K / BK;
     unsigned voffA[2], voffB[2];
 #pragma unroll
@@ -341,7 +352,7 @@
 #define ATTN_STORE16(p,v) (*(u32x4*)(p)=(v))
 #endif
 template<int THRL> __device__ __forceinline__ void attn_unit(int b,int h,int qb,const bf16*Q,const bf16*__restrict__ K,const bf16*__restrict__ V,bf16*O,const bf16*__restrict__ SZ,char*shm){
-  const int tid=threadIdx.x,lane=tid&63,r32=lane&31,hi=lane>>5; const int wid=__builtin_amdgcn_readfirstlane(tid>>6);
+  int tid_=threadIdx.x; asm volatile("":"+v"(tid_)); const int tid=tid_,lane=tid&63,r32=lane&31,hi=lane>>5; const int wid=__builtin_amdgcn_readfirstlane(tid>>6);
   const long rowbase=(long)b*SEQ; const int q0=qb*QB;
   const bf16*Qw=Q+(rowbase+q0+wid*QBLK)*DM+h*D;
   const bf16*Kh=K+rowbase*DM+h*D,*Vh=V+rowbase*DM+h*D;
@@ -535,7 +546,7 @@
 constexpr size_t MiB = 1u << 20;
 constexpr size_t WS_W_IN_A = 0 * MiB, WS_W_GLU = 4 * MiB, WS_W_OUT_A = 6 * MiB, WS_W_KV = 8 * MiB, WS_W_IN_B = 12 * MiB, WS_W_OUT_B = 16 * MiB;
 constexpr size_t WS_W_F = 18 * MiB;
-constexpr size_t WS_MODP = 19 * MiB;
+constexpr size_t WS_MODP = 220 * MiB;
 constexpr size_t WS_GATE = 21 * MiB;
 constexpr size_t WS_ABAR = 21 * MiB + 128 * 1024, WS_AL = WS_ABAR + 32 * 1024, WS_BFRAG = WS_AL + 32 * 1024, WS_CFRAG = WS_BFRAG + 256 * 1024;
 constexpr size_t WS_CTL = 21 * MiB + 768 * 1024, CTL_ZERO_BYTES = 16384;
@@ -546,7 +557,7 @@
 constexpr size_t WS_R3 = 120 * MiB;
 constexpr size_t WS_QO = 152 * MiB, WS_SZ = 184 * MiB;
 constexpr size_t WS_LF = 216 * MiB;
-constexpr size_t WS_END = 217 * MiB;
+constexpr size_t WS_END = 224 * MiB;
 constexpr int LDS_BYTES = 147456;
 
 __device__ __forceinline__ unsigned f2bf(float f) { unsigned u = __builtin_bit_cast(unsigned, f); return (u + 0x7fffu + ((u >> 16) & 1u)) >> 16; }
@@ -606,7 +617,7 @@
 
 __device__ __forceinline__ XcdBarrier xcd_barrier_post(unsigned* bar, volatile LAS unsigned* st) {
     XcdBarrier b; b.bar = bar; b.x = xb_xcc_id(); b.st = st;
-    if (threadIdx.x == 0) (void)xb_add(&bar[XB_XCNT(b.x)], 1u);
+    if (threadIdx.x == 0) st[2] = xb_add(&bar[XB_XCNT(b.x)], 1u);
     return b;
 }
 __device__ __forceinline__ void xcd_barrier_complete(unsigned* bar, unsigned x, unsigned& nloc, unsigned& nx) {
@@ -651,6 +662,36 @@
     }
     __syncthreads();
 }
+#define REP_LOOP(k) REP_LOOP_(REP_P##k)
+#define REP_LOOP_(n) REP_LOOP__(n)
+#define REP_LOOP__(n) REP_LOOP_##n
+#define REP_LOOP_1
+#define REP_LOOP_2 _Pragma("unroll 1") for (int rep_ = 0; rep_ < 2; ++rep_)
+#define REP_LOOP_3 _Pragma("unroll 1") for (int rep_ = 0; rep_ < 3; ++rep_)
+#ifndef REP_P0
+#define REP_P0 1
+#endif
+#ifndef REP_P1
+#define REP_P1 1
+#endif
+#ifndef REP_P2
+#define REP_P2 1
+#endif
+#ifndef REP_P3
+#define REP_P3 1
+#endif
+#ifndef REP_P4
+#define REP_P4 1
+#endif
+#ifndef REP_P5
+#define REP_P5 1
+#endif
+#ifndef REP_P6
+#define REP_P6 1
+#endif
+#ifndef REP_P7
+#define REP_P7 1
+#endif
 #ifndef PH_MASK
 #define PH_MASK 0x3ff
 #endif
@@ -681,240 +722,309 @@
 __device__ __forceinline__ void mod_vectors(const float* MODP, const float* bias, const float* g, int b, int cbase, LAS float* GS, LAS float* SH, int tid) {
     for (int k = tid; k < D; k += NWAVES * 64) { float sh = bias[k], sc = bias[D + k];
 #pragma unroll
-        for (int ks = 0; ks < 8; ++ks) { const float* p = MODP + (size_t)(ks * 8 + b) * 8192 + cbase + k; sh += p[0]; sc += p[D]; }
+        for (int ks = 0; ks < 16; ++ks) { const float* p = MODP + (size_t)(ks * 8 + b) * 8192 + cbase + k; sh += p[0]; sc += p[D]; }
         GS[k] = g[k] * (1.0f + sc); SH[k] = sh; }
 }
 
-template <int PASS> __device__ __forceinline__ void s5_scan(LAS unsigned char* lds, const bf16u* UZ, bf16u* Y1, const float2* ABAR, const float2* AL, const bf16u* BFRAG, const bf16u* CFRAG, float4* E, const float* Dvec, int gw, int NGW, int wave, int lane) {
-    LAS unsigned char* Sl = lds + wave * 8704;
+template <int PASS> __device__ __forceinline__ void s5_scan(LAS unsigned char* lds, const bf16u* UZp, bf16u* Y1, const float2* ABARp, const float2* ALp, const bf16u* BFRAGp, const bf16u* CFRAGp, const float* Dvec, int blk, int wave, int lane) {
+    LAS unsigned char* Sl = lds + wave * 9728;
+    LAS unsigned char* Ul = Sl + 8704;
     const int j = lane & 31, hi = lane >> 5;
-    for (int task = gw; task < 2048; task += NGW) {
-        const int seg = task & 7, g = (task >> 3) & 63, bp = task >> 9;
-        const float2 a0 = ABAR[g * 64 + j], a1 = ABAR[g * 64 + 32 + j];
+    LAS f32x4* El = (LAS f32x4*)(lds + 8 * 9728);
+    {
+        const int seg = wave, g = blk & 63, bp = blk >> 6;
+        if (PASS == 0 && seg == 7) return;
+        const int seqA = (j >> 2) & 1, timeA = (j & 3) + 4 * (j >> 3);
+        const bf16u* ap = UZp + ((size_t)((bp + 4 * seqA) * SEQ + seg * 256 + timeA)) * 2048 + g * 16 + 8 * hi;
+        bf16x8 at[4];
+#pragma unroll
+        for (int q = 0; q < 4; ++q) at[q] = *(const bf16x8*)(ap + (size_t)q * 16 * 2048);
+        f32x4 ev[7];
+        if (PASS == 1) {
+#pragma unroll
+            for (int k = 0; k < 7; ++k) ev[k] = (k < seg) ? El[k * 64 + lane] : (f32x4){0.f, 0.f, 0.f, 0.f}; }
+        const float2 a0 = ABARp[g * 64 + j], a1 = ABARp[g * 64 + 32 + j];
         bf16x8 bfr[4], cfr[4];
 #pragma unroll
-        for (int c = 0; c < 4; ++c) bfr[c] = *(const bf16x8*)(BFRAG + ((size_t)(g * 4 + c) * 64 + lane) * 8);
+        for (int c = 0; c < 4; ++c) bfr[c] = *(const bf16x8*)(BFRAGp + ((size_t)(g * 4 + c) * 64 + lane) * 8);
         if (PASS == 1) {
 #pragma unroll
-            for (int c = 0; c < 4; ++c) cfr[c] = *(const bf16x8*)(CFRAG + ((size_t)(g * 4 + c) * 64 + lane) * 8); }
-        const int seqA = (j >> 2) & 1, timeA = (j & 3) + 4 * (j >> 3);
-        const bf16u* ap = UZ + ((size_t)((bp + 4 * seqA) * SEQ + seg * 256 + timeA)) * 2048 + g * 16 + 8 * hi;
+            for (int c = 0; c < 4; ++c) cfr[c] = *(const bf16x8*)(CFRAGp + ((size_t)(g * 4 + c) * 64 + lane) * 8); }
         float s0r = 0.f, s0i = 0.f, s1r = 0.f, s1i = 0.f;
-        if (PASS == 1) { const float2 l0 = AL[g * 64 + j], l1 = AL[g * 64 + 32 + j];
-            for (int k = 0; k < seg; ++k) { const float4 e = E[((size_t)((bp * 64 + g) * 8 + k)) * 64 + lane];
+        if (PASS == 1) { const float2 l0 = ALp[g * 64 + j], l1 = ALp[g * 64 + 32 + j];
+#pragma unroll
+            for (int k = 0; k < 7; ++k) if (k < seg) { const f32x4 e = ev[k];
                 const float n0r = l0.x * s0r - l0.y * s0i + e.x, n0i = l0.x * s0i + l0.y * s0r + e.y; s0r = n0r; s0i = n0i;
                 const float n1r = l1.x * s1r - l1.y * s1i + e.z, n1i = l1.x * s1i + l1.y * s1r + e.w; s1r = n1r; s1i = n1i; } }
         const float dv = (PASS == 1) ? Dvec[g * 16 + (lane & 15)] : 0.f;
-        bf16x8 a_next = *(const bf16x8*)ap;
 #pragma unroll 1
-        for (int tile = 0; tile < 16; ++tile) {
-            const bf16x8 a = a_next; if (tile < 15) a_next = *(const bf16x8*)(ap + (size_t)(tile + 1) * 16 * 2048);
-            f32x16 acc[4];
-#pragma unroll
-            for (int c = 0; c < 4; ++c) { f32x16 z = {}; acc[c] = __builtin_amdgcn_mfma_f32_32x32x16_bf16(a, bfr[c], z, 0, 0, 0); }
-#pragma unroll
-            for (int r = 0; r < 16; ++r) {
-                const float n0r = a0.x * s0r - a0.y * s0i + acc[0][r], n0i = a0.x * s0i + a0.y * s0r + acc[1][r]; s0r = n0r; s0i = n0i; acc[0][r] = n0r; acc[1][r] = n0i;
-                const float n1r = a1.x * s1r - a1.y * s1i + acc[2][r], n1i = a1.x * s1i + a1.y * s1r + acc[3][r]; s1r = n1r; s1i = n1i; acc[2][r] = n1r; acc[3][r] = n1i; }
-            if (PASS == 1) {
-#pragma unroll
-                for (int r = 0; r < 16; ++r) { const int row = crow16(r, hi);
-                    *(LAS unsigned*)(Sl + row * 272 + 4 * j) = pg8::cvt_pk_bf16(acc[0][r], acc[1][r]);
-                    *(LAS unsigned*)(Sl + row * 272 + 128 + 4 * j) = pg8::cvt_pk_bf16(acc[2][r], acc[3][r]); }
-                LDS_WAIT();
-                f32x4 Y[2] = {{0.f, 0.f, 0.f, 0.f}, {0.f, 0.f, 0.f, 0.f}};
-#pragma unroll
-                for (int mt = 0; mt < 2; ++mt)
-#pragma unroll
-                    for (int ks = 0; ks < 4; ++ks) { const bf16x8 af = *(const LAS bf16x8*)(Sl + (16 * mt + (lane & 15)) * 272 + (32 * ks + 8 * (lane >> 4)) * 2);
-                        Y[mt] = __builtin_amdgcn_mfma_f32_16x16x32_bf16(af, cfr[ks], Y[mt], 0, 0, 0); }
-                LDS_WAIT();
-                const int ch = lane & 15, lq = lane >> 4;
-#pragma unroll
-                for (int mt = 0; mt < 2; ++mt)
-#pragma unroll
-                    for (int q = 0; q < 4; ++q) { const int time = q + 8 * mt + 4 * (lq >> 1), bb = bp + 4 * (lq & 1);
-                        const size_t tok = (size_t)bb * SEQ + seg * 256 + tile * 16 + time;
-                        const float uval = __uint_as_float((unsigned)UZ[tok * 2048 + g * 16 + ch] << 16);
-                        const float y = gelu_tanh(Y[mt][q] + dv * uval);
-                        Y1[tok * D + g * 16 + ch] = (bf16u)f2bf(y); }
+        for (int tg = 0; tg < 4; ++tg) {
+#pragma unroll
+            for (int tq = 0; tq < 4; ++tq) {
+                const int tile = tg * 4 + tq;
+                bf16x8 a = at[tq];
+                asm volatile("" : "+v"(a) : "v"(s0r), "v"(s1r));
+                if (tg < 3) at[tq] = *(const bf16x8*)(ap + (size_t)(tile + 4) * 16 * 2048);
+                f32x16 acc[4];
+#pragma unroll
+                for (int c = 0; c < 4; ++c) { f32x16 z = {}; acc[c] = __builtin_amdgcn_mfma_f32_32x32x16_bf16(a, bfr[c], z, 0, 0, 0); }
+                if (PASS == 1) *(LAS bf16x8*)(Ul + j * 32 + hi * 16) = a;
+#pragma unroll
+                for (int r = 0; r < 16; ++r) {
+                    const float n0r = a0.x * s0r - a0.y * s0i + acc[0][r], n0i = a0.x * s0i + a0.y * s0r + acc[1][r]; s0r = n0r; s0i = n0i; acc[0][r] = n0r; acc[1][r] = n0i;
+                    const float n1r = a1.x * s1r - a1.y * s1i + acc[2][r], n1i = a1.x * s1i + a1.y * s1r + acc[3][r]; s1r = n1r; s1i = n1i; acc[2][r] = n1r; acc[3][r] = n1i; }
+                if (PASS == 1) {
+#pragma unroll
+                    for (int r = 0; r < 16; ++r) { const int row = crow16(r, hi);
+                        *(LAS unsigned*)(Sl + row * 272 + 4 * j) = pg8::cvt_pk_bf16(acc[0][r], acc[1][r]);
+                        *(LAS unsigned*)(Sl + row * 272 + 128 + 4 * j) = pg8::cvt_pk_bf16(acc[2][r], acc[3][r]); }
+                    LDS_WAIT();
+                    f32x4 Y[2] = {{0.f, 0.f, 0.f, 0.f}, {0.f, 0.f, 0.f, 0.f}};
+#pragma unroll
+                    for (int mt = 0; mt < 2; ++mt)
+#pragma unroll
+                        for (int ks = 0; ks < 4; ++ks) { const bf16x8 af = *(const LAS bf16x8*)(Sl + (16 * mt + (lane & 15)) * 272 + (32 * ks + 8 * (lane >> 4)) * 2);
+                            Y[mt] = __builtin_amdgcn_mfma_f32_16x16x32_bf16(af, cfr[ks], Y[mt], 0, 0, 0); }
+                    const int ch = lane & 15, lq = lane >> 4;
+                    unsigned yoff = (unsigned)((((bp + 4 * (lq & 1)) * SEQ + seg * 256 + tile * 16 + 4 * (lq >> 1)) * D + g * 16 + ch) * 2);
+                    asm volatile("" : "+v"(yoff));
+                    float uv[2][4];
+#pragma unroll
+                    for (int mt = 0; mt < 2; ++mt)
+#pragma unroll
+                        for (int q = 0; q < 4; ++q) uv[mt][q] = __uint_as_float((unsigned)(*(const LAS unsigned short*)(Ul + (16 * mt + 4 * lq + q) * 32 + ch * 2)) << 16);
+                    LDS_WAIT();
+#pragma unroll
+                    for (int mt = 0; mt < 2; ++mt)
+#pragma unroll
+                        for (int q = 0; q < 4; ++q) { const float y = gelu_tanh(Y[mt][q] + dv * uv[mt][q]);
+                            *(bf16u*)((char*)Y1 + (yoff + (unsigned)((q + 8 * mt) * D * 2))) = (bf16u)f2bf(y); }
+                }
             }
         }
-        if (PASS == 0) E[((size_t)((bp * 64 + g) * 8 + seg)) * 64 + lane] = make_float4(s0r, s0i, s1r, s1i);
-    }
-}
-
+        if (PASS == 0) El[seg * 64 + lane] = (f32x4){s0r, s0i, s1r, s1i};
+    }
+}
+
+
+#define W_IN_A ((bf16u*)(GAS bf16u*)(ws + WS_W_IN_A))
+#define W_GLU ((bf16u*)(GAS bf16u*)(ws + WS_W_GLU))
+#define W_OUT_A ((bf16u*)(GAS bf16u*)(ws + WS_W_OUT_A))
+#define W_KV ((bf16u*)(GAS bf16u*)(ws + WS_W_KV))
+#define W_IN_B ((bf16u*)(GAS bf16u*)(ws + WS_W_IN_B))
+#define W_OUT_B ((bf16u*)(GAS bf16u*)(ws + WS_W_OUT_B))
+#define W_F ((bf16u*)(GAS bf16u*)(ws + WS_W_F))
+#define MODP ((float*)(GAS float*)(ws + WS_MODP))
+#define GATE ((float*)(GAS float*)(ws + WS_GATE))
+#define ABAR ((float2*)(GAS float2*)(ws + WS_ABAR))
+#define AL ((float2*)(GAS float2*)(ws + WS_AL))
+#define BFRAG ((bf16u*)(GAS bf16u*)(ws + WS_BFRAG))
+#define CFRAG ((bf16u*)(GAS bf16u*)(ws + WS_CFRAG))
+#define E ((float4*)(GAS float4*)(ws + WS_E))
+#define UZ ((bf16u*)(GAS bf16u*)(ws + WS_UZ))
+#define KB ((bf16u*)(GAS bf16u*)(ws + WS_K))
+#define VB ((bf16u*)(GAS bf16u*)(ws + WS_V))
+#define R2 ((bf16u*)(GAS bf16u*)(ws + WS_R2))
+#define R3 ((bf16u*)(GAS bf16u*)(ws + WS_R3))
+#define QO ((bf16u*)(GAS bf16u*)(ws + WS_QO))
+#define SZ ((bf16u*)(GAS bf16u*)(ws + WS_SZ))
+#define LF ((float*)(GAS float*)(ws + WS_LF))
+__device__ __forceinline__ const float* arg_in(const Args& a, int k) { asm volatile("" : "+s"(k)); return (const float*)(const GAS float*)a.in[k]; }
+#define AIN(k) arg_in(args, (k))
+#define PHASE_WS GAS unsigned char* ws = (GAS unsigned char*)args.ws; asm volatile("" : "+s"(ws))
 __global__ void __launch_bounds__(NWAVES * 64, 2) fwd_mega(Args args) {
     extern __shared__ __attribute__((aligned(16))) unsigned char lds_raw[];
     cg::grid_group grid = cg::this_grid();
     LAS unsigned char* lds = (LAS unsigned char*)lds_raw;
     const int tid = threadIdx.x, lane = tid & 63, wave = __builtin_amdgcn_readfirstlane(tid >> 6);
     const int G = gridDim.x, bx = blockIdx.x;
-    const int vcu = (G % 8 == 0) ? (bx % 8) * (G / 8) + bx / 8 : bx;
-    const int gw = vcu * NWAVES + wave, NGW = G * NWAVES;
-    unsigned char* ws = args.ws;
-    const float* x = args.in[0]; const float* cnd = args.in[1];
-    bf16u* W_IN_A = (bf16u*)(ws + WS_W_IN_A); bf16u* W_GLU = (bf16u*)(ws + WS_W_GLU); bf16u* W_OUT_A = (bf16u*)(ws + WS_W_OUT_A);
-    bf16u* W_KV = (bf16u*)(ws + WS_W_KV); bf16u* W_IN_B = (bf16u*)(ws + WS_W_IN_B); bf16u* W_OUT_B = (bf16u*)(ws + WS_W_OUT_B); bf16u* W_F = (bf16u*)(ws + WS_W_F);
-    float* MODP = (float*)(ws + WS_MODP); float* GATE = (float*)(ws + WS_GATE);
-    float2* ABAR = (float2*)(ws + WS_ABAR); float2* AL = (float2*)(ws + WS_AL); bf16u* BFRAG = (bf16u*)(ws + WS_BFRAG); bf16u* CFRAG = (bf16u*)(ws + WS_CFRAG);
-    float4* E = (float4*)(ws + WS_E);
-    bf16u* UZ = (bf16u*)(ws + WS_UZ); bf16u* KB = (bf16u*)(ws + WS_K); bf16u* VB = (bf16u*)(ws + WS_V);
-    bf16u* R2 = (bf16u*)(ws + WS_R2); bf16u* R3 = (bf16u*)(ws + WS_R3); bf16u* QO = (bf16u*)(ws + WS_QO); bf16u* SZ = (bf16u*)(ws + WS_SZ);
-    float* LF = (float*)(ws + WS_LF);
-    float* out = args.out;
+    int vcu = (G % 8 == 0) ? (bx % 8) * (G / 8) + bx / 8 : bx;
+    int gw = vcu * NWAVES + wave; const int NGW = G * NWAVES; int cid = bx;
+    float* const out = args.out;
     volatile LAS unsigned* MISC = (volatile LAS unsigned*)(lds + 131072 + 320);
     if (tid < 32) MISC[tid] = 0u;
     __syncthreads();
-    XcdBarrier bar = xcd_barrier_post((unsigned*)(ws + WS_CTL), MISC + 8);
+    XcdBarrier bar = xcd_barrier_post((unsigned*)(args.ws + WS_CTL), MISC + 8);
     if (args.ws == nullptr) grid.sync();
 #define GRID_BAR() xcd_barrier(bar)
 
 #if (PH_MASK >> 0) & 1
+    REP_LOOP(0) {
+    PHASE_WS;
     {
+        const float* cndp = AIN(1);
         LAS float* SC = (LAS float*)(lds + 73728);
-        for (int idx = tid; idx < 8 * D; idx += NWAVES * 64) { const int b = idx >> 10, k = idx & 1023; const float cv = cnd[idx]; SC[k * 8 + b] = cv * sigm_f(cv); }
+        for (int idx = tid; idx < 8 * D; idx += NWAVES * 64) { const int b = idx >> 10, k = idx & 1023; const float cv = cndp[idx]; SC[k * 8 + b] = cv * sigm_f(cv); }
         __syncthreads();
         LAS float* scr = (LAS float*)(lds + wave * 8704);
         constexpr int I_2048 = (D / 64) * (2048 / 32), I_1024 = (D / 64) * (1024 / 32);
-        constexpr int NT_ITEMS = 3 * I_2048 + 3 * I_1024, NITEMS = NT_ITEMS + 1024;
+        constexpr int NT_ITEMS = 3 * I_2048 + 3 * I_1024, NITEMS = NT_ITEMS + 2048;
         for (int it = gw; it < NITEMS; it += NGW) {
             int r = it;
             if (r < NT_ITEMS) {
-                if (r < I_2048) { p0_transpose_item(args.in[5], 2048, D, 2048, W_IN_A, scr, r, lane); continue; } r -= I_2048;
-                if (r < I_2048) { p0_transpose_item(args.in[20], 2064, D, 2048, W_KV, scr, r, lane); continue; } r -= I_2048;
-                if (r < I_2048) { p0_transpose_item(args.in[26], 2048, D, 2048, W_IN_B, scr, r, lane); continue; } r -= I_2048;
-                if (r < I_1024) { p0_transpose_item(args.in[14], 1024, D, 1024, W_GLU, scr, r, lane); continue; } r -= I_1024;
-                if (r < I_1024) { p0_transpose_item(args.in[16], 1024, D, 1024, W_OUT_A, scr, r, lane); continue; } r -= I_1024;
-                p0_transpose_item(args.in[28], 1024, D, 1024, W_OUT_B, scr, r, lane); continue;
+                if (r < I_2048) { p0_transpose_item(AIN(5), 2048, D, 2048, W_IN_A, scr, r, lane); continue; } r -= I_2048;
+                if (r < I_2048) { p0_transpose_item(AIN(20), 2064, D, 2048, W_KV, scr, r, lane); continue; } r -= I_2048;
+                if (r < I_2048) { p0_transpose_item(AIN(26), 2048, D, 2048, W_IN_B, scr, r, lane); continue; } r -= I_2048;
+                if (r < I_1024) { p0_transpose_item(AIN(14), 1024, D, 1024, W_GLU, scr, r, lane); continue; } r -= I_1024;
+                if (r < I_1024) { p0_transpose_item(AIN(16), 1024, D, 1024, W_OUT_A, scr, r, lane); continue; } r -= I_1024;
+                p0_transpose_item(AIN(28), 1024, D, 1024, W_OUT_B, scr, r, lane); continue;
             }
             r -= NT_ITEMS;
-            const int col = (r >> 3) * 64 + lane, ks = r & 7;
+            const int col = (r >> 4) * 64 + lane, ks = r & 15;
             const float* W; int ldw, cc;
-            if (col < 3072) { W = args.in[3]; ldw = 3072; cc = col; } else if (col < 5120) { W = args.in[18]; ldw = 2048; cc = col - 3072; } else { W = args.in[24]; ldw = 3072; cc = col - 5120; }
+            if (col < 3072) { W = AIN(3); ldw = 3072; cc = col; } else if (col < 5120) { W = AIN(18); ldw = 2048; cc = col - 3072; } else { W = AIN(24); ldw = 3072; cc = col - 5120; }
             float acc8[8] = {0.f, 0.f, 0.f, 0.f, 0.f, 0.f, 0.f, 0.f};
-            const float* wp = W + (size_t)(ks * 128) * ldw + cc;
-#pragma unroll 8
-            for (int k = 0; k < 128; ++k) { const float w = wp[(size_t)k * ldw];
-                const f32x4 s0 = *(const LAS f32x4*)(SC + (ks * 128 + k) * 8), s1 = *(const LAS f32x4*)(SC + (ks * 128 + k) * 8 + 4);
+            const float* wp = W + (size_t)(ks * 64) * ldw + cc;
+#pragma unroll 16
+            for (int k = 0; k < 64; ++k) { const float w = wp[(size_t)k * ldw];
+                const f32x4 s0 = *(const LAS f32x4*)(SC + (ks * 64 + k) * 8), s1 = *(const LAS f32x4*)(SC + (ks * 64 + k) * 8 + 4);
                 acc8[0] += s0.x * w; acc8[1] += s0.y * w; acc8[2] += s0.z * w; acc8[3] += s0.w * w; acc8[4] += s1.x * w; acc8[5] += s1.y * w; acc8[6] += s1.z * w; acc8[7] += s1.w * w; }
 #pragma unroll
             for (int b = 0; b < 8; ++b) MODP[(size_t)(ks * 8 + b) * 8192 + col] = acc8[b];
         }
         const int gtid = vcu * (NWAVES * 64) + tid, NGT = G * NWAVES * 64;
-        for (int idx = gtid; idx < 16 * D; idx += NGT) { const int jf = idx >> 10, k = idx & 1023; W_F[idx] = (bf16u)f2bf(args.in[20][(size_t)k * 2064 + 2048 + jf]); }
-        for (int idx = gtid; idx < NG * NST; idx += NGT) {
-            const int g = idx >> 6, p = idx & 63;
-            const double dt = exp((double)args.in[6][g]), ar = (double)args.in[7][idx], ai = (double)args.in[8][idx];
+        for (int idx = gtid; idx < 16 * D; idx += NGT) { const int jf = idx >> 10, k = idx & 1023; W_F[idx] = (bf16u)f2bf(AIN(20)[(size_t)k * 2064 + 2048 + jf]); }
+        for (int it = gtid; it < NG * NST * 16; it += NGT) {
+            const int idx = it >> 4, ch = it & 15, g = idx >> 6, p = idx & 63;
+            const double dt = exp((double)AIN(6)[g]), ar = (double)AIN(7)[idx], ai = (double)AIN(8)[idx];
             const double mag = exp(ar * dt); double sn, cs; sincos_d(ai * dt, sn, cs);
             const double abr = mag * cs, abi = mag * sn, den = ar * ar + ai * ai, nr = abr - 1.0;
             const double cr = (nr * ar + abi * ai) / den, ci = (abi * ar - nr * ai) / den;
-            ABAR[idx] = make_float2((float)abr, (float)abi);
-            double pr = abr, pi = abi;
-#pragma unroll 1
-            for (int q = 0; q < 8; ++q) { const double t = pr * pr - pi * pi; pi = 2.0 * pr * pi; pr = t; }
-            AL[idx] = make_float2((float)pr, (float)pi);
-            const float* Bre = args.in[9] + (size_t)idx * 16; const float* Bim = args.in[10] + (size_t)idx * 16;
-            const int c0 = (p >> 5) * 2;
-#pragma unroll 1
-            for (int ch = 0; ch < 16; ++ch) { const double br = Bre[ch], bi = Bim[ch]; const double bbr = cr * br - ci * bi, bbi = cr * bi + ci * br;
-                const int l = (ch >> 3) * 32 + (p & 31), jj = ch & 7;
-                BFRAG[((size_t)(g * 4 + c0) * 64 + l) * 8 + jj] = (bf16u)f2bf((float)bbr); BFRAG[((size_t)(g * 4 + c0 + 1) * 64 + l) * 8 + jj] = (bf16u)f2bf((float)bbi); }
-#pragma unroll 1
-            for (int ch = 0; ch < 16; ++ch) { const float cre = args.in[11][(size_t)(g * 16 + ch) * 64 + p], cim = args.in[12][(size_t)(g * 16 + ch) * 64 + p];
-#pragma unroll
-                for (int ri = 0; ri < 2; ++ri) { const int kap = 2 * p + ri, ks2 = kap >> 5, l = ((kap & 31) >> 3) * 16 + ch, jj = kap & 7;
-                    CFRAG[((size_t)(g * 4 + ks2) * 64 + l) * 8 + jj] = (bf16u)f2bf(ri == 0 ? cre : -cim); } }
+            if (ch == 0) { ABAR[idx] = make_float2((float)abr, (float)abi);
+                double pr = abr, pi = abi;
+#pragma unroll
+                for (int q = 0; q < 8; ++q) { const double t = pr * pr - pi * pi; pi = 2.0 * pr * pi; pr = t; }
+                AL[idx] = make_float2((float)pr, (float)pi); }
+            { const double br = AIN(9)[(size_t)idx * 16 + ch], bi = AIN(10)[(size_t)idx * 16 + ch]; const double bbr = cr * br - ci * bi, bbi = cr * bi + ci * br;
+              const int c0 = (p >> 5) * 2, l = (ch >> 3) * 32 + (p & 31), jj = ch & 7;
+              BFRAG[((size_t)(g * 4 + c0) * 64 + l) * 8 + jj] = (bf16u)f2bf((float)bbr); BFRAG[((size_t)(g * 4 + c0 + 1) * 64 + l) * 8 + jj] = (bf16u)f2bf((float)bbi); }
+            { const float cre = AIN(11)[(size_t)(g * 16 + ch) * 64 + p], cim = AIN(12)[(size_t)(g * 16 + ch) * 64 + p];
+#pragma unroll
+              for (int ri = 0; ri < 2; ++ri) { const int kap = 2 * p + ri, ks2 = kap >> 5, l = ((kap & 31) >> 3) * 16 + ch, jj = kap & 7;
+                  CFRAG[((size_t)(g * 4 + ks2) * 64 + l) * 8 + jj] = (bf16u)f2bf(ri == 0 ? cre : -cim); } }
         }
     }
 #endif
     GRID_BAR();
+    }
+    {
+        if (tid == 0) { unsigned ok = (G % 8 == 0) ? 1u : 0u;
+            for (unsigned jx = 0; jx < 16; ++jx) { const unsigned c = xb_ld(&bar.bar[XB_XCNT(jx)]); ok &= (jx < 8 ? (c == (unsigned)(G / 8)) : (c == 0u)) ? 1u : 0u; }
+            MISC[11] = ok; }
+        __syncthreads();
+        const int okm = __builtin_amdgcn_readfirstlane((int)MISC[11]), xrank = __builtin_amdgcn_readfirstlane((int)MISC[10]), xcc = (int)bar.x;
+        if (okm) { cid = xrank * 8 + xcc; vcu = xcc * (G / 8) + xrank; gw = vcu * NWAVES + wave; }
+    }
 
 #if (PH_MASK >> 1) & 1
+    REP_LOOP(1) {
+    PHASE_WS;
     {
         if (tid < 64) { const int idx = vcu * 64 + tid; if (idx < 2 * 8 * D) { const int which = idx >> 13, b = (idx >> 10) & 7, n = idx & 1023;
-                const int col = which == 0 ? 2048 + n : 5120 + 2048 + n; float s = which == 0 ? args.in[4][2048 + n] : args.in[25][2048 + n];
-#pragma unroll
-                for (int ks = 0; ks < 8; ++ks) s += MODP[(size_t)(ks * 8 + b) * 8192 + col];
+                const int col = which == 0 ? 2048 + n : 5120 + 2048 + n; float s = which == 0 ? AIN(4)[2048 + n] : AIN(25)[2048 + n];
+#pragma unroll
+                for (int ks = 0; ks < 16; ++ks) s += MODP[(size_t)(ks * 8 + b) * 8192 + col];
                 GATE[idx] = s; } }
         LAS float* GS = (LAS float*)lds; LAS float* SH = GS + D;
         for (int v = vcu; v < M / 64; v += G) {
             __syncthreads();
-            mod_vectors(MODP, args.in[4], args.in[2], v >> 5, 0, GS, SH, tid);
+            mod_vectors(MODP, AIN(4), AIN(2), v >> 5, 0, GS, SH, tid);
             __syncthreads();
-            norm_rows<1>(x, v, wave, lane, GS, SH, R2, GS, SH, R2);
+            norm_rows<1>(AIN(0), v, wave, lane, GS, SH, R2, GS, SH, R2);
         }
     }
 #endif
     GRID_BAR();
+    }
 
 #if (PH_MASK >> 2) & 1
-    { pg8::Gemm g{R2, W_IN_A, M, 2048, D}; pg8::StaticOrder S; S.init(M, 2048, G, bx); pg8::EpiStore Ep{UZ, 2048};
+    REP_LOOP(2) {
+    PHASE_WS;
+    { pg8::Gemm g{R2, W_IN_A, M, 2048, D}; pg8::StaticOrder S; S.init(M, 2048, G, cid); pg8::EpiStore Ep{UZ, 2048};
       pg8::gemm_phase<pg8::EpiStore, pg8::StaticOrder, true, true>(lds, g, S, Ep); }
 #endif
     GRID_BAR();
+    }
 
 #if (PH_MASK >> 3) & 1
-    s5_scan<0>(lds, UZ, R2, ABAR, AL, BFRAG, CFRAG, E, args.in[13], gw, NGW, wave, lane);
+    REP_LOOP(3) {
+    PHASE_WS;
+    for (int blk = vcu; blk < 256; blk += G) {
+        __syncthreads();
+        s5_scan<0>(lds, UZ, R2, ABAR, AL, BFRAG, CFRAG, AIN(13), blk, wave, lane);
+        __syncthreads();
+        s5_scan<1>(lds, UZ, R2, ABAR, AL, BFRAG, CFRAG, AIN(13), blk, wave, lane);
+    }
 #endif
     GRID_BAR();
-    s5_scan<1>(lds, UZ, R2, ABAR, AL, BFRAG, CFRAG, E, args.in[13], gw, NGW, wave, lane);
+    }
+
+#if (PH_MASK >> 4) & 1
+    REP_LOOP(4) {
+    PHASE_WS;
+    { pg8::Gemm g{R2, W_GLU, M, 1024, D}; pg8::StaticOrder S; S.init(M, 1024, G, cid); pg8::EpiGlu Ep{R2, UZ + 1024, AIN(15), R3};
+      pg8::gemm_phase<pg8::EpiGlu, pg8::StaticOrder, true, true>(lds, g, S, Ep); }
+#endif
     GRID_BAR();
-
-#if (PH_MASK >> 4) & 1
-    { pg8::Gemm g{R2, W_GLU, M, 1024, D}; pg8::StaticOrder S; S.init(M, 1024, G, bx); pg8::EpiGlu Ep{R2, UZ + 1024, args.in[15], R3};
-      pg8::gemm_phase<pg8::EpiGlu, pg8::StaticOrder, true, true>(lds, g, S, Ep); }
+    }
+
+#if (PH_MASK >> 5) & 1
+    REP_LOOP(5) {
+    PHASE_WS;
+    { pg8::Gemm g{R3, W_OUT_A, M, 1024, D}; pg8::StaticOrder S; S.init(M, 1024, G, cid); pg8::EpiRes Ep{AIN(0), GATE, out};
+      pg8::gemm_phase<pg8::EpiRes, pg8::StaticOrder, true, true>(lds, g, S, Ep); }
 #endif
     GRID_BAR();
-
-#if (PH_MASK >> 5) & 1
-    { pg8::Gemm g{R3, W_OUT_A, M, 1024, D}; pg8::StaticOrder S; S.init(M, 1024, G, bx); pg8::EpiRes Ep{x, GATE, out};
-      pg8::gemm_phase<pg8::EpiRes, pg8::StaticOrder, true, true>(lds, g, S, Ep); }
-#endif
-    GRID_BAR();
+    }
 
 #if (PH_MASK >> 6) & 1
+    REP_LOOP(6) {
+    PHASE_WS;
     {
         LAS float* GS0 = (LAS float*)lds; LAS float* SH0 = GS0 + D; LAS float* GS1 = SH0 + D; LAS float* SH1 = GS1 + D;
         for (int v = vcu; v < M / 64; v += G) {
             __syncthreads();
-            mod_vectors(MODP, args.in[19], args.in[17], v >> 5, 3072, GS0, SH0, tid);
-            mod_vectors(MODP, args.in[25], args.in[23], v >> 5, 5120, GS1, SH1, tid);
+            mod_vectors(MODP, AIN(19), AIN(17), v >> 5, 3072, GS0, SH0, tid);
+            mod_vectors(MODP, AIN(25), AIN(23), v >> 5, 5120, GS1, SH1, tid);
             __syncthreads();
             norm_rows<2>(out, v, wave, lane, GS0, SH0, R2, GS1, SH1, R3);
         }
     }
 #endif
     GRID_BAR();
+    }
 
 #if (PH_MASK >> 7) & 1
+    REP_LOOP(7) {
+    PHASE_WS;
     {
         for (int t = gw; t < M / 16; t += NGW) {
             f32x4 acc = {0.f, 0.f, 0.f, 0.f};
             const bf16u* ap = R2 + (size_t)(16 * t + (lane & 15)) * D + 8 * (lane >> 4); const bf16u* bp = W_F + (size_t)(lane & 15) * D + 8 * (lane >> 4);
 #pragma unroll 8
             for (int ks = 0; ks < 32; ++ks) acc = __builtin_amdgcn_mfma_f32_16x16x32_bf16(*(const bf16x8*)(ap + ks * 32), *(const bf16x8*)(bp + ks * 32), acc, 0, 0, 0);
-            const float fb = args.in[21][lane & 15];
+            const float fb = AIN(21)[lane & 15];
 #pragma unroll
             for (int r = 0; r < 4; ++r) { const float xl = acc[r] + fb; const float ls = fminf(xl, 0.f) - log1pf(__expf(-fabsf(xl)));
                 LF[(size_t)(16 * t + 4 * (lane >> 4) + r) * NH + (lane & 15)] = ls; }
         }
-        { pg8::Gemm g{R2, W_KV, M, 2048, D}; pg8::StaticOrder S; S.init(M, 2048, G, bx); pg8::EpiHeadNorm<false> Ep{KB, VB, args.in[22], 1.0f};
+        { pg8::Gemm g{R2, W_KV, M, 2048, D}; pg8::StaticOrder S; S.init(M, 2048, G, cid); pg8::EpiHeadNorm<false> Ep{KB, VB, AIN(22), 1.0f};
           pg8::gemm_phase<pg8::EpiHeadNorm<false>, pg8::StaticOrder, true, true>(lds, g, S, Ep); }
-        { pg8::Gemm g{R3, W_IN_B, M, 2048, D}; pg8::StaticOrder S; S.init(M, 2048, G, bx); pg8::EpiHeadNorm<true> Ep{QO, SZ, args.in[27], C2};
+        { pg8::Gemm g{R3, W_IN_B, M, 2048, D}; pg8::StaticOrder S; S.init(M, 2048, G, cid); pg8::EpiHeadNorm<true> Ep{QO, SZ, AIN(27), C2};
           pg8::gemm_phase<pg8::EpiHeadNorm<true>, pg8::StaticOrder, true, true>(lds, g, S, Ep); }
     }
 #endif
     GRID_BAR();
+    }
 
 #if (PH_MASK >> 8) & 1
-    { const attn_body::AttnTensors AT{(const attn_body::bf16*)QO, (const attn_body::bf16*)KB, (const attn_body::bf16*)VB, (attn_body::bf16*)QO, (const attn_body::bf16*)SZ, LF};
+    { PHASE_WS; const attn_body::AttnTensors AT{(const attn_body::bf16*)QO, (const attn_body::bf16*)KB, (const attn_body::bf16*)VB, (attn_body::bf16*)QO, (const attn_body::bf16*)SZ, LF};
       attn_body::attn_phase<8>((char*)lds_raw, AT, vcu, G); }
 #endif
     GRID_BAR();
 
 #if (PH_MASK >> 9) & 1
-    { pg8::Gemm g{QO, W_OUT_B, M, 1024, D}; pg8::StaticOrder S; S.init(M, 1024, G, bx); pg8::EpiRes Ep{out, GATE + 8 * D, out};
+    { PHASE_WS; pg8::Gemm g{QO, W_OUT_B, M, 1024, D}; pg8::StaticOrder S; S.init(M, 1024, G, cid); pg8::EpiRes Ep{out, GATE + 8 * D, out};
       pg8::gemm_phase<pg8::EpiRes, pg8::StaticOrder, true, true>(lds, g, S, Ep); }
 #endif
 }
```

New measurement: 674.4 us. 1.05x faster.
